# Kernel tuning notes

Measured on AMD Instinct MI355X. Metric: run time of the kernel, lower is better.

The kernel has to match this reference:

```python
"""One inference step of a hybrid streaming encoder layer stack (DEPTH layers).

Each layer uses parallel head groups (Hymba-style) with sandwich RMSNorm:
  hn = RMSNorm(x); z = hn @ w_in  (one combined projection, columns split into
  [rglru gate | rglru input | gmlp u | gmlp v]);
  mixer A: causal depthwise conv (width 4) + RG-LRU over 8 block-diagonal heads, * gelu(gate);
  mixer B: gMLP spatial gating over 4 head groups, chunks of 128 positions, chunk-causal
           (64-frame blocks) masked 128x128 position-mixing matrix per head group;
  per-group output RMSNorm, concat, single output projection w_o, post-RMSNorm, residual add;
  channel mixer: up-projection -> causal depthwise conv (width 3) -> GeGLU -> down-projection,
  pre/post RMSNorm, residual add.

Inputs:
  x_prompt       (BATCH, SEQ, D_MODEL)       first SEQ frames of new streams (positions 0..SEQ-1)
  x_sample       (DEC_BATCH, DEC_SEQ, D_MODEL) next frames of running streams (positions PAST_LEN..)
  state_lru_h    (DEPTH, DEC_BATCH, D_A)     RG-LRU hidden state after PAST_LEN frames
  state_lru_conv (DEPTH, DEC_BATCH, 3, D_A)  last 3 pre-conv RG-LRU input rows
  state_ffn_conv (DEPTH, DEC_BATCH, 2, 2*D_FF) last 2 up-projected FFN rows
  weights with a leading DEPTH axis.
Outputs (tuple):
  y_prompt              (BATCH, SEQ, D_MODEL)
  y_sample              (DEC_BATCH, DEC_SEQ, D_MODEL)
  new_lru_h_prompt      (DEPTH, BATCH, D_A)
  new_lru_conv_prompt   (DEPTH, BATCH, 3, D_A)
  new_ffn_conv_prompt   (DEPTH, BATCH, 2, 2*D_FF)
  new_lru_h_sample      (DEPTH, DEC_BATCH, D_A)
  new_lru_conv_sample   (DEPTH, DEC_BATCH, 3, D_A)
  new_ffn_conv_sample   (DEPTH, DEC_BATCH, 2, 2*D_FF)
  new_gmlp_v_sample     (DEPTH, DEC_BATCH, DEC_SEQ, D_B)  normalised v rows of the new 128-chunk
"""
import jax, jax.numpy as jnp
from jax import lax

D_MODEL = 1024
BATCH = 8
SEQ = 2048
DEPTH = 1
DEC_BATCH = 16
DEC_SEQ = 64

CHUNK = 64
D_MIX = D_MODEL
D_A = D_MIX // 2
D_B = D_MIX - D_A
A_HEADS = 8
A_HEAD_DIM = D_A // A_HEADS
B_HEADS = 4
B_HEAD_DIM = D_B // B_HEADS
GMLP_CHUNK = 128
LRU_CONV = 4
LRU_C = 8.0
D_FF = 3 * D_MODEL
FFN_CONV = 3
D_IN = 2 * D_A + 2 * D_B
EPS = 1e-6


def rmsnorm(x, g):
    xf = x.astype(jnp.float32)
    y = xf * lax.rsqrt(jnp.mean(xf * xf, axis=-1, keepdims=True) + EPS) * g.astype(jnp.float32)
    return y.astype(x.dtype)


def layernorm(x, g, b):
    xf = x.astype(jnp.float32)
    mu = jnp.mean(xf, axis=-1, keepdims=True)
    var = jnp.mean(jnp.square(xf - mu), axis=-1, keepdims=True)
    y = (xf - mu) * lax.rsqrt(var + EPS) * g.astype(jnp.float32) + b.astype(jnp.float32)
    return y.astype(x.dtype)


def causal_dwconv(x, prev, w, b):
    """x (B,T,C), prev (B,K-1,C) earlier rows, w (K,C), b (C). Returns y and new last K-1 rows."""
    k = w.shape[0]
    t = x.shape[1]
    xp = jnp.concatenate([prev.astype(x.dtype), x], axis=1)
    y = b
    for j in range(k):
        y = y + xp[:, j:j + t] * w[j]
    return y.astype(x.dtype), xp[:, xp.shape[1] - (k - 1):]


def rg_lru(x, h0, w_r, b_r, w_i, b_i, lam, reset_first):
    """x (B,T,D_A) conv output, h0 (B,D_A). Per-token linear recurrence via associative scan."""
    bsz, t, _ = x.shape
    xf = x.astype(jnp.float32)
    xh = xf.reshape(bsz, t, A_HEADS, A_HEAD_DIM)
    r = jax.nn.sigmoid(jnp.einsum('bthd,hde->bthe', xh, w_r.astype(jnp.float32)).reshape(bsz, t, D_A) + b_r)
    i = jax.nn.sigmoid(jnp.einsum('bthd,hde->bthe', xh, w_i.astype(jnp.float32)).reshape(bsz, t, D_A) + b_i)
    log_a = -LRU_C * r * jax.nn.softplus(-lam.astype(jnp.float32))
    a = jnp.exp(log_a)
    mult = jnp.sqrt(-jnp.expm1(2.0 * log_a))
    if reset_first:
        mult = mult.at[:, 0].set(1.0)
    bterm = mult * (i * xf)
    bterm = bterm.at[:, 0].add(a[:, 0] * h0.astype(jnp.float32))

    def combine(c1, c2):
        a1, b1 = c1
        a2, b2 = c2
        return a1 * a2, a2 * b1 + b2

    _, h = lax.associative_scan(combine, (a, bterm), axis=1)
    return h.astype(x.dtype), h[:, -1].astype(x.dtype)


def spatial_gate(u, vn, w_s, b_s):
    """u, vn (B,T,D_B); T starts at a 128-chunk boundary; T multiple of 128 or T < 128."""
    bsz, t, _ = vn.shape
    l = min(t, GMLP_CHUNK)
    n = t // l
    vh = vn.reshape(bsz, n, l, B_HEADS, B_HEAD_DIM)
    blk = jnp.arange(l) // CHUNK
    mask = blk[:, None] >= blk[None, :]
    w = jnp.where(mask[None], w_s[:, :l, :l], 0.0)
    s = jnp.einsum('hij,bcjhd->bcihd', w, vh) + b_s[:, :l].T[None, None, :, :, None]
    return (u * s.reshape(bsz, t, D_B)).astype(u.dtype)


def layer(x, h0, conv_prev, ffn_prev, reset_first,
          g_pre1, w_in, w_conv_a, b_conv_a, w_r, b_r, w_i, b_i, lam, g_out_a,
          g_v, b_v, w_s, b_s, g_out_b, w_o, g_post1,
          g_pre2, w_up, w_conv_f, b_conv_f, w_down, g_post2):
    hn = rmsnorm(x, g_pre1)
    z = hn @ w_in
    gate_a = z[..., :D_A]
    xa = z[..., D_A:2 * D_A]
    u = z[..., 2 * D_A:2 * D_A + D_B]
    v = z[..., 2 * D_A + D_B:]
    xa_c, new_conv = causal_dwconv(xa, conv_prev, w_conv_a, b_conv_a)
    h, h_last = rg_lru(xa_c, h0, w_r, b_r, w_i, b_i, lam, reset_first)
    ya = rmsnorm(h * jax.nn.gelu(gate_a), g_out_a)
    vn = layernorm(v, g_v, b_v)
    yb = rmsnorm(spatial_gate(u, vn, w_s, b_s), g_out_b)
    mix = jnp.concatenate([ya, yb], axis=-1) @ w_o
    x = x + rmsnorm(mix, g_post1)
    hn2 = rmsnorm(x, g_pre2)
    up = hn2 @ w_up
    upc, new_ffn = causal_dwconv(up, ffn_prev, w_conv_f, b_conv_f)
    f = (jax.nn.gelu(upc[..., :D_FF]) * upc[..., D_FF:]) @ w_down
    x = x + rmsnorm(f, g_post2)
    return x, h_last, new_conv, new_ffn, vn


def setup_inputs(seed: int = 0) -> dict:
    key = jax.random.key(seed)
    ks = iter(jax.random.split(key, 40))
    nrm = lambda shape, s: jax.random.normal(next(ks), shape, jnp.float32) * s
    gain = lambda shape: 1.0 + nrm(shape, 0.05)
    a_base = jax.random.uniform(next(ks), (DEPTH, D_A), jnp.float32, 0.9, 0.999)
    a_root = a_base ** (1.0 / LRU_C)
    lam = jnp.log(a_root) - jnp.log1p(-a_root)
    return {
        "x_prompt": nrm((BATCH, SEQ, D_MODEL), 1.0),
        "x_sample": nrm((DEC_BATCH, DEC_SEQ, D_MODEL), 1.0),
        "state_lru_h": nrm((DEPTH, DEC_BATCH, D_A), 0.5),
        "state_lru_conv": nrm((DEPTH, DEC_BATCH, LRU_CONV - 1, D_A), 1.0),
        "state_ffn_conv": nrm((DEPTH, DEC_BATCH, FFN_CONV - 1, 2 * D_FF), 1.0),
        "g_pre1": gain((DEPTH, D_MODEL)),
        "w_in": nrm((DEPTH, D_MODEL, D_IN), D_MODEL ** -0.5),
        "w_conv_a": nrm((DEPTH, LRU_CONV, D_A), LRU_CONV ** -0.5),
        "b_conv_a": nrm((DEPTH, D_A), 0.02),
        "w_r": nrm((DEPTH, A_HEADS, A_HEAD_DIM, A_HEAD_DIM), A_HEAD_DIM ** -0.5),
        "b_r": nrm((DEPTH, D_A), 0.02),
        "w_i": nrm((DEPTH, A_HEADS, A_HEAD_DIM, A_HEAD_DIM), A_HEAD_DIM ** -0.5),
        "b_i": nrm((DEPTH, D_A), 0.02),
        "lam": lam,
        "g_out_a": gain((DEPTH, D_A)),
        "g_v": gain((DEPTH, D_B)),
        "b_v": nrm((DEPTH, D_B), 0.02),
        "w_s": nrm((DEPTH, B_HEADS, GMLP_CHUNK, GMLP_CHUNK), GMLP_CHUNK ** -0.5),
        "b_s": gain((DEPTH, B_HEADS, GMLP_CHUNK)),
        "g_out_b": gain((DEPTH, D_B)),
        "w_o": nrm((DEPTH, D_MIX, D_MODEL), D_MIX ** -0.5),
        "g_post1": gain((DEPTH, D_MODEL)),
        "g_pre2": gain((DEPTH, D_MODEL)),
        "w_up": nrm((DEPTH, D_MODEL, 2 * D_FF), D_MODEL ** -0.5),
        "w_conv_f": nrm((DEPTH, FFN_CONV, 2 * D_FF), FFN_CONV ** -0.5),
        "b_conv_f": nrm((DEPTH, 2 * D_FF), 0.02),
        "w_down": nrm((DEPTH, D_FF, D_MODEL), D_FF ** -0.5),
        "g_post2": gain((DEPTH, D_MODEL)),
    }


def reference(x_prompt, x_sample, state_lru_h, state_lru_conv, state_ffn_conv,
              g_pre1, w_in, w_conv_a, b_conv_a, w_r, b_r, w_i, b_i, lam, g_out_a,
              g_v, b_v, w_s, b_s, g_out_b, w_o, g_post1,
              g_pre2, w_up, w_conv_f, b_conv_f, w_down, g_post2):
    bp = x_prompt.shape[0]
    xp, xs = x_prompt, x_sample
    hp_l, cp_l, fp_l, hs_l, cs_l, fs_l, vs_l = [], [], [], [], [], [], []
    for l in range(DEPTH):
        w = (g_pre1[l], w_in[l], w_conv_a[l], b_conv_a[l], w_r[l], b_r[l], w_i[l], b_i[l], lam[l],
             g_out_a[l], g_v[l], b_v[l], w_s[l], b_s[l], g_out_b[l], w_o[l], g_post1[l],
             g_pre2[l], w_up[l], w_conv_f[l], b_conv_f[l], w_down[l], g_post2[l])
        h0_p = jnp.zeros((bp, D_A), xp.dtype)
        conv0_p = jnp.zeros((bp, LRU_CONV - 1, D_A), xp.dtype)
        ffn0_p = jnp.zeros((bp, FFN_CONV - 1, 2 * D_FF), xp.dtype)
        xp, hp, cp, fp, _ = layer(xp, h0_p, conv0_p, ffn0_p, True, *w)
        xs, hs, cs, fs, vs = layer(xs, state_lru_h[l], state_lru_conv[l], state_ffn_conv[l], False, *w)
        hp_l.append(hp); cp_l.append(cp); fp_l.append(fp)
        hs_l.append(hs); cs_l.append(cs); fs_l.append(fs); vs_l.append(vs)
    return (xp, xs,
            jnp.stack(hp_l), jnp.stack(cp_l), jnp.stack(fp_l),
            jnp.stack(hs_l), jnp.stack(cs_l), jnp.stack(fs_l), jnp.stack(vs_l))
```

## Files before the change

kernel.hip:

```cpp
#include <hip/hip_runtime.h>
#include <cstdio>
#include <cstdint>
namespace pg8 {
#define PG8_LAS __attribute__((address_space(3)))
typedef unsigned short bf16_t;
typedef short bf16x8 __attribute__((ext_vector_type(8)));
typedef float f32x4 __attribute__((ext_vector_type(4)));
typedef unsigned u32x4 __attribute__((ext_vector_type(4)));
constexpr int BM = 256, BK = 64, HALF = 128, HTB = HALF * BK * 2  , STAGE_BYTES = 8 * HTB, NXCD = 8, WGM = 8;

__host__ __device__ __forceinline__ int lds_byte(int r, int c) { const int st = (r >> 4) * 2 + (c >> 5), rr = r & 15, cc = c & 31, ob = rr * 64 + cc * 2; return st * 1024 + (ob ^ (((ob >> 9) & 1) << 5)); }
__host__ __device__ __forceinline__ void stage_rc(int b, int& R, int& C) { const int st = b / 1024, sb = b % 1024, swz = sb ^ (((sb >> 9) & 1) << 5); R = (st >> 1) * 16 + swz / 64; C = (st & 1) * 32 + (swz % 64) / 2; }
__host__ __device__ __forceinline__ int perm32(int rho) { const int n = rho >> 4, i = rho & 15; return 8 * (i >> 2) + 4 * n + (i & 3); }

struct Unit { int pm, pn; };
struct Gemm { const bf16_t* A; const bf16_t* Bt; int M, N, K; };

struct StaticOrder {
    int nM, nN, nwg, G, c;
    __host__ __device__ void init(int M, int N, int G_, int c_) { nM = M / BM; nN = N / BM; nwg = nM * nN; G = G_; c = c_; }
    __host__ __device__ bool next(int i, Unit& u) const {
        const long L = (long)i * G + c; if (L >= nwg) return false;
        int wgid = (int)L; { const int q = nwg / NXCD, r = nwg % NXCD, xcd = wgid % NXCD, off = wgid / NXCD; wgid = (xcd < r ? xcd * (q + 1) : r * (q + 1) + (xcd - r) * q) + off; }
        const int nig = WGM * nN, gid = wgid / nig, fm = gid * WGM, gsz = (nM - fm) < WGM ? (nM - fm) : WGM;
        u.pm = fm + ((wgid % nig) % gsz); u.pn = (wgid % nig) / gsz; return true;
    }
    __device__ __forceinline__ void a_ready(const Unit&) const {}
    __device__ __forceinline__ void done(const Unit&) const {}
};

__device__ __forceinline__ unsigned cvt_pk_bf16(float lo, float hi) { unsigned r; asm volatile("v_cvt_pk_bf16_f32 %0, %1, %2" : "=v"(r) : "v"(lo), "v"(hi)); return r; }
typedef float f32x2 __attribute__((ext_vector_type(2)));
__device__ __forceinline__ f32x2 gelu_pk(f32x2 v) {
    const f32x2 av = __builtin_elementwise_abs(v), d = av * 0.2316418882f + 1.0f;
    f32x2 t; t.x = __builtin_amdgcn_rcpf(d.x); t.y = __builtin_amdgcn_rcpf(d.y);
    f32x2 q = t * 0.5307027145f + (-0.7265760135f); q = q * t + 0.7107068705f; q = q * t + (-0.142248368f); q = q * t + 0.127414796f; q = q * t;
    const f32x2 s = (v * v) * (-0.72134752044f);
    f32x2 e; e.x = __builtin_amdgcn_exp2f(s.x); e.y = __builtin_amdgcn_exp2f(s.y);
    const f32x2 m = v * (q * e), r = v - m;
    f32x2 o; o.x = v.x < 0.f ? m.x : r.x; o.y = v.y < 0.f ? m.y : r.y; return o;
}

template <int ACT  > struct EpiBf16 {
    static constexpr bool PERM = true, AFTER_DRAIN = false; static_assert(ACT == 0 || ACT == 1, "EpiBf16: ACT is 0 (none) or 1 (gelu_pk)");
    bf16_t* O; int ldc; const float* bias; int split_cols; size_t split_stride; float scale0;
    __device__ __forceinline__ void operator()(const f32x4 (&acc)[2][2][4][2], const Unit& u, int wr, int wc, int fr, int fq) const {
        const int row0 = u.pm * BM + wr * 64 + fr; int colt = u.pn * BM; bf16_t* base = O;
        float sc = 1.f; if (split_cols) { const int t = colt / split_cols; base += (size_t)t * split_stride; colt -= t * split_cols; if (t == 0) sc = scale0; }
        const int col0 = colt + wc * 32 + 8 * fq, bcol0 = u.pn * BM + wc * 32 + 8 * fq;
        f32x4 bv[2][2];
#pragma unroll
        for (int bj = 0; bj < 2; ++bj)
#pragma unroll
            for (int n = 0; n < 2; ++n) bv[bj][n] = bias ? *(const f32x4*)(bias + bcol0 + bj * HALF + 4 * n) : (f32x4){0.f, 0.f, 0.f, 0.f};
#pragma unroll
        for (int ai = 0; ai < 2; ++ai)
#pragma unroll
            for (int m = 0; m < 4; ++m) { bf16_t* rowp = base + (size_t)(row0 + ai * HALF + m * 16) * ldc + col0;
#pragma unroll
                for (int bj = 0; bj < 2; ++bj) { f32x4 v0 = acc[ai][bj][m][0] + bv[bj][0], v1 = acc[ai][bj][m][1] + bv[bj][1];
                    if (ACT == 1) { f32x2 a = gelu_pk((f32x2){v0[0], v0[1]}), b = gelu_pk((f32x2){v0[2], v0[3]}), c = gelu_pk((f32x2){v1[0], v1[1]}), d = gelu_pk((f32x2){v1[2], v1[3]});
                        v0 = (f32x4){a.x, a.y, b.x, b.y}; v1 = (f32x4){c.x, c.y, d.x, d.y}; }
                    v0 = v0 * sc; v1 = v1 * sc; u32x4 w; w.x = cvt_pk_bf16(v0[0], v0[1]); w.y = cvt_pk_bf16(v0[2], v0[3]); w.z = cvt_pk_bf16(v1[0], v1[1]); w.w = cvt_pk_bf16(v1[2], v1[3]);
                    *(u32x4*)(rowp + bj * HALF) = w; } }
    }
};
struct EpiF32 {
    static constexpr bool PERM = false, AFTER_DRAIN = false;
    float* C; int ldc; const float* bias;
    __device__ __forceinline__ void operator()(const f32x4 (&acc)[2][2][4][2], const Unit& u, int wr, int wc, int fr, int fq) const {
        const int row0 = u.pm * BM + wr * 64 + fr, col0 = u.pn * BM + wc * 32 + 4 * fq;
        f32x4 bv[2][2];
#pragma unroll
        for (int bj = 0; bj < 2; ++bj)
#pragma unroll
            for (int n = 0; n < 2; ++n) bv[bj][n] = bias ? *(const f32x4*)(bias + col0 + bj * HALF + n * 16) : (f32x4){0.f, 0.f, 0.f, 0.f};
#pragma unroll
        for (int ai = 0; ai < 2; ++ai)
#pragma unroll
            for (int m = 0; m < 4; ++m) { float* rowp = C + (size_t)(row0 + ai * HALF + m * 16) * ldc + col0;
#pragma unroll
                for (int bj = 0; bj < 2; ++bj)
#pragma unroll
                    for (int n = 0; n < 2; ++n) *(f32x4*)(rowp + bj * HALF + n * 16) = acc[ai][bj][m][n] + bv[bj][n]; }
    }
};
__device__ __forceinline__ float dpp_shr1(float old, float src) { return __builtin_bit_cast(float, __builtin_amdgcn_update_dpp(__builtin_bit_cast(int, old), __builtin_bit_cast(int, src), 0x111, 0xf, 0xf, false)); }
__device__ __forceinline__ float dpp_shr2(float old, float src) { return __builtin_bit_cast(float, __builtin_amdgcn_update_dpp(__builtin_bit_cast(int, old), __builtin_bit_cast(int, src), 0x112, 0xf, 0xf, false)); }
__device__ __forceinline__ float dpp_ror1(float src) { return __builtin_bit_cast(float, __builtin_amdgcn_update_dpp(0, __builtin_bit_cast(int, src), 0x121, 0xf, 0xf, false)); }
__device__ __forceinline__ float dpp_ror2(float src) { return __builtin_bit_cast(float, __builtin_amdgcn_update_dpp(0, __builtin_bit_cast(int, src), 0x122, 0xf, 0xf, false)); }
__device__ __forceinline__ float gelu_tanh(float x) {
    const float t = x * x, inner = x * (2.302208198f + 0.102943240f * t);
    return x * __builtin_amdgcn_rcpf(1.0f + __builtin_amdgcn_exp2f(-inner));
}
__device__ __forceinline__ f32x4 bf4_to_f4(const bf16_t* p) { const unsigned long long w = *(const unsigned long long*)p;
    return (f32x4){__builtin_bit_cast(float, (unsigned)(w << 16)), __builtin_bit_cast(float, (unsigned)w & 0xffff0000u), __builtin_bit_cast(float, (unsigned)(w >> 32) << 16), __builtin_bit_cast(float, (unsigned)(w >> 32) & 0xffff0000u)}; }

struct EpiConvGeglu {
    static constexpr bool PERM = true, AFTER_DRAIN = false;
    bf16_t* HB;
    const bf16_t* UB;
    const float* state;
    const float* wcv;
    const float* bcv;
    float* out_p;
    float* out_s;
    __device__ __forceinline__ void operator()(const f32x4 (&acc)[2][2][4][2], const Unit& u, int wr, int wc, int fr, int fq) const {
        const int cgb = u.pn * 128 + wc * 32 + 8 * fq;
        const int npb = u.pn * 256 + wc * 32 + 8 * fq;
#pragma unroll
        for (int n = 0; n < 2; ++n) {
            const int cg = cgb + 4 * n;
            const f32x4 w0g = *(const f32x4*)(wcv + cg), w1g = *(const f32x4*)(wcv + 6144 + cg), w2g = *(const f32x4*)(wcv + 12288 + cg), bg = *(const f32x4*)(bcv + cg);
            const f32x4 w0v = *(const f32x4*)(wcv + 3072 + cg), w1v = *(const f32x4*)(wcv + 6144 + 3072 + cg), w2v = *(const f32x4*)(wcv + 12288 + 3072 + cg), bv = *(const f32x4*)(bcv + 3072 + cg);
#pragma unroll
            for (int ai = 0; ai < 2; ++ai) {
                const int r0 = u.pm * BM + ai * HALF + wr * 64;
                f32x4 c1g, c2g, c1v, c2v;
                if (r0 >= 16384) { const float* st = state + (size_t)((r0 - 16384) >> 6) * 2 * 6144;
                    c2g = *(const f32x4*)(st + cg); c1g = *(const f32x4*)(st + 6144 + cg); c2v = *(const f32x4*)(st + 3072 + cg); c1v = *(const f32x4*)(st + 6144 + 3072 + cg); }
                else if ((r0 & 2047) == 0) { c1g = c2g = c1v = c2v = (f32x4){0.f, 0.f, 0.f, 0.f}; }
                else { const bf16_t* ub = UB + (size_t)(2 * (r0 >> 6)) * 6144 + npb + 4 * n;
                    c2g = bf4_to_f4(ub); c1g = bf4_to_f4(ub + 6144); c2v = bf4_to_f4(ub + 128); c1v = bf4_to_f4(ub + 6144 + 128); }
#pragma unroll
                for (int m = 0; m < 4; ++m) {
                    const f32x4 xg = acc[ai][0][m][n], xv = acc[ai][1][m][n];
                    f32x4 o1g, o2g, o1v, o2v;
                    if (m == 0) { o1g = c1g; o1v = c1v; o2g = (fr == 0) ? c2g : c1g; o2v = (fr == 0) ? c2v : c1v; }
                    else { const f32x4 pg = acc[ai][0][m > 0 ? m - 1 : 0][n], pv = acc[ai][1][m > 0 ? m - 1 : 0][n];
#pragma unroll
                        for (int e = 0; e < 4; ++e) { o1g[e] = dpp_ror1(pg[e]); o2g[e] = dpp_ror2(pg[e]); o1v[e] = dpp_ror1(pv[e]); o2v[e] = dpp_ror2(pv[e]); } }
                    float res[4];
#pragma unroll
                    for (int e = 0; e < 4; ++e) {
                        const float g1 = dpp_shr1(o1g[e], xg[e]), g2 = dpp_shr2(o2g[e], xg[e]);
                        const float v1 = dpp_shr1(o1v[e], xv[e]), v2 = dpp_shr2(o2v[e], xv[e]);
                        const float cgv = bg[e] + w0g[e] * g2 + w1g[e] * g1 + w2g[e] * xg[e];
                        const float cvv = bv[e] + w0v[e] * v2 + w1v[e] * v1 + w2v[e] * xv[e];
                        res[e] = gelu_tanh(cgv) * cvv;
                    }
                    typedef unsigned u32x2v __attribute__((ext_vector_type(2)));
                    u32x2v w; w.x = cvt_pk_bf16(res[0], res[1]); w.y = cvt_pk_bf16(res[2], res[3]);
                    *(u32x2v*)(HB + (size_t)(r0 + 16 * m + fr) * 3072 + cg) = w;
                }
                const bool smp = r0 >= 16384;
                if ((smp || (((r0 + 64) & 2047) == 0)) && fr >= 14) {
                    float* o = (smp ? out_s + (size_t)((r0 - 16384) >> 6) * 2 * 6144 : out_p + (size_t)(r0 >> 11) * 2 * 6144) + (fr - 14) * 6144;
                    *(f32x4*)(o + cg) = acc[ai][0][3][n]; *(f32x4*)(o + 3072 + cg) = acc[ai][1][3][n];
                }
            }
        }
    }
};
template <class Epi, class Sched, bool ALIGN_EPI = false, bool SP2 = false>
__device__ __forceinline__ void gemm_phase(PG8_LAS unsigned char* lds, const Gemm g, const Sched& S, const Epi& E) {
    const int tid = threadIdx.x, wid = __builtin_amdgcn_readfirstlane(tid >> 6), lane = tid & 63, wr = wid >> 2, wc = wid & 3, fr = lane & 15, fq = lane >> 4;
    const int K = g.K, nt = K / BK;
    unsigned voffA[2], voffB[2];
#pragma unroll
    for (int i = 0; i < 2; ++i) { int R, C; stage_rc(tid * 16 + i * 8192, R, C); const int Rb = Epi::PERM ? ((R & ~31) + perm32(R & 31)) : R;
        voffA[i] = (unsigned)(R * K + C) * 2u; voffB[i] = (unsigned)(Rb * K + C) * 2u; }
    const size_t kstep = (size_t)(BK * 2);
    const size_t hstep = (size_t)HALF * K * 2;
    const size_t tstep = 2 * hstep;
    const unsigned ldsw = (unsigned)wid * 1024u;
    const int aoff = lds_byte(wr * 64 + fr, fq * 8), boff = lds_byte(wc * 32 + fr, fq * 8);
#define PG8_SA(b, h) (((b) * 2 + (h)) * HTB)
#define PG8_SB(b, h) ((4 + (b) * 2 + (h)) * HTB)
#define PG8_STAGE(bufoff, gbase, voff) do { _Pragma("unroll") for (int _i = 0; _i < 2; ++_i) \
        __builtin_amdgcn_global_load_lds((const unsigned*)((const char*)(gbase) + (voff)[_i]), (PG8_LAS unsigned*)(lds + (bufoff) + ldsw + _i * 8192), 16, 0, 0); } while (0)
#define PG8_LDA(dst, b, h) do { _Pragma("unroll") for (int m = 0; m < 4; ++m) _Pragma("unroll") for (int k = 0; k < 2; ++k) dst[m][k] = *(const PG8_LAS bf16x8*)(lds + PG8_SA(b, h) + aoff + m * 2048 + k * 1024); } while (0)
#define PG8_LDB(dst, b, h) do { _Pragma("unroll") for (int n = 0; n < 2; ++n) _Pragma("unroll") for (int k = 0; k < 2; ++k) dst[n][k] = *(const PG8_LAS bf16x8*)(lds + PG8_SB(b, h) + boff + n * 2048 + k * 1024); } while (0)
#define PG8_MMA(ai, bj, At, Bt) do { __builtin_amdgcn_s_setprio(1); _Pragma("unroll") for (int m = 0; m < 4; ++m) _Pragma("unroll") for (int n = 0; n < 2; ++n) _Pragma("unroll") for (int k = 0; k < 2; ++k) \
        acc[ai][bj][m][n] = __builtin_amdgcn_mfma_f32_16x16x32_bf16(Bt[n][k], At[m][k], acc[ai][bj][m][n], 0, 0, 0); __builtin_amdgcn_s_setprio(0); } while (0)
#define PG8_WAIT_V(n) asm volatile("s_waitcnt vmcnt(" #n ")" ::: "memory")
#define PG8_WAIT_L(n) asm volatile("s_waitcnt lgkmcnt(" #n ")" ::: "memory")
#define PG8_BAR __builtin_amdgcn_s_barrier()
#define PG8_SCHED __builtin_amdgcn_sched_barrier(0)
    Unit cur, nxt; int ui = 0;
    if (!S.next(0, cur)) return;
    f32x4 acc[2][2][4][2];
#pragma unroll
    for (int a = 0; a < 2; ++a)
#pragma unroll
        for (int b = 0; b < 2; ++b)
#pragma unroll
            for (int m = 0; m < 4; ++m)
#pragma unroll
                for (int n = 0; n < 2; ++n) acc[a][b][m][n] = (f32x4){0.f, 0.f, 0.f, 0.f};
    bf16x8 At[4][2], B0[2][2], B1[2][2];
    const char* cA = (const char*)g.A + (size_t)cur.pm * tstep; const char* cB = (const char*)g.Bt + (size_t)cur.pn * tstep;
    S.a_ready(cur);
    if constexpr (SP2) {
        PG8_STAGE(PG8_SB(0, 0), cB, voffB); PG8_STAGE(PG8_SB(0, 1), cB + hstep, voffB); PG8_STAGE(PG8_SA(0, 0), cA, voffA); PG8_STAGE(PG8_SA(0, 1), cA + hstep, voffA);
        if (wr == 1) PG8_BAR;
        PG8_WAIT_V(2); PG8_BAR;
        PG8_STAGE(PG8_SB(1, 0), cB + kstep, voffB); PG8_STAGE(PG8_SA(1, 0), cA + kstep, voffA); PG8_STAGE(PG8_SB(1, 1), cB + hstep + kstep, voffB);
        PG8_WAIT_V(6); PG8_BAR;
    } else {
        PG8_STAGE(PG8_SB(0, 0), cB, voffB); PG8_STAGE(PG8_SA(0, 0), cA, voffA); PG8_STAGE(PG8_SB(0, 1), cB + hstep, voffB); PG8_STAGE(PG8_SA(0, 1), cA + hstep, voffA);
        if (wr == 1) PG8_BAR;
        PG8_WAIT_V(4); PG8_BAR;
        PG8_STAGE(PG8_SB(1, 0), cB + kstep, voffB); PG8_STAGE(PG8_SA(1, 0), cA + kstep, voffA); PG8_STAGE(PG8_SB(1, 1), cB + hstep + kstep, voffB);
        PG8_WAIT_V(6); PG8_BAR;
    }
    for (;;) {
        const bool has_next = S.next(ui + 1, nxt);
        const char* nA = has_next ? (const char*)g.A + (size_t)nxt.pm * tstep : cA; const char* nB = has_next ? (const char*)g.Bt + (size_t)nxt.pn * tstep : cB;
        for (int t = 0; t < nt; t += 2) {
            const bool last = (t == nt - 2);
            const char* a1 = cA + (size_t)(t + 1) * kstep;
            const char* a2 = last ? nA : cA + (size_t)(t + 2) * kstep; const char* b2 = last ? nB : cB + (size_t)(t + 2) * kstep;
            const char* a3 = a2 + kstep; const char* b3 = b2 + kstep;
            if (last && has_next) S.a_ready(nxt);
            if constexpr (SP2) {
            PG8_LDB(B0, 0, 0); PG8_LDB(B1, 0, 1); PG8_SCHED; PG8_LDA(At, 0, 0); PG8_STAGE(PG8_SA(1, 1), a1 + hstep, voffA);
            PG8_WAIT_V(8); PG8_WAIT_L(0); PG8_BAR; PG8_MMA(0, 0, At, B0); PG8_MMA(0, 1, At, B1); PG8_BAR; PG8_SCHED;
            PG8_LDA(At, 0, 1); PG8_STAGE(PG8_SB(0, 0), b2, voffB); PG8_STAGE(PG8_SB(0, 1), b2 + hstep, voffB); PG8_STAGE(PG8_SA(0, 0), a2, voffA);
            PG8_WAIT_V(8); PG8_WAIT_L(0); PG8_BAR; PG8_MMA(1, 0, At, B0); PG8_MMA(1, 1, At, B1); PG8_BAR; PG8_SCHED;
            PG8_LDB(B0, 1, 0); PG8_LDB(B1, 1, 1); PG8_SCHED; PG8_LDA(At, 1, 0); PG8_STAGE(PG8_SA(0, 1), a2 + hstep, voffA);
            PG8_WAIT_V(8); PG8_WAIT_L(0); PG8_BAR; PG8_MMA(0, 0, At, B0); PG8_MMA(0, 1, At, B1); PG8_BAR; PG8_SCHED;
            PG8_LDA(At, 1, 1); PG8_STAGE(PG8_SB(1, 0), b3, voffB); PG8_STAGE(PG8_SB(1, 1), b3 + hstep, voffB); PG8_STAGE(PG8_SA(1, 0), a3, voffA);
            PG8_WAIT_V(8); PG8_WAIT_L(0); PG8_BAR; PG8_MMA(1, 0, At, B0); PG8_MMA(1, 1, At, B1); PG8_BAR; PG8_SCHED;
            } else {
            PG8_LDB(B0, 0, 0); PG8_SCHED; PG8_LDA(At, 0, 0); PG8_STAGE(PG8_SA(1, 1), a1 + hstep, voffA);
            PG8_WAIT_L(8); PG8_BAR; PG8_WAIT_L(0); PG8_MMA(0, 0, At, B0); PG8_BAR; PG8_SCHED;
            PG8_LDB(B1, 0, 1); PG8_STAGE(PG8_SB(0, 0), b2, voffB);
            PG8_BAR; PG8_WAIT_L(0); PG8_MMA(0, 1, At, B1); PG8_BAR;
            PG8_LDA(At, 0, 1); PG8_STAGE(PG8_SA(0, 0), a2, voffA);
            PG8_BAR; PG8_WAIT_L(0); PG8_MMA(1, 0, At, B0); PG8_BAR; PG8_SCHED;
            PG8_STAGE(PG8_SB(0, 1), b2 + hstep, voffB);
            PG8_WAIT_V(6); PG8_BAR; PG8_MMA(1, 1, At, B1); PG8_BAR;
            PG8_LDB(B0, 1, 0); PG8_SCHED; PG8_LDA(At, 1, 0); PG8_STAGE(PG8_SA(0, 1), a2 + hstep, voffA);
            PG8_WAIT_L(8); PG8_BAR; PG8_WAIT_L(0); PG8_MMA(0, 0, At, B0); PG8_BAR; PG8_SCHED;
            PG8_LDB(B1, 1, 1); PG8_STAGE(PG8_SB(1, 0), b3, voffB);
            PG8_BAR; PG8_WAIT_L(0); PG8_MMA(0, 1, At, B1); PG8_BAR;
            PG8_LDA(At, 1, 1); PG8_STAGE(PG8_SA(1, 0), a3, voffA);
            PG8_BAR; PG8_WAIT_L(0); PG8_MMA(1, 0, At, B0); PG8_BAR; PG8_SCHED;
            PG8_STAGE(PG8_SB(1, 1), b3 + hstep, voffB);
            PG8_WAIT_V(6); PG8_BAR; PG8_MMA(1, 1, At, B1); PG8_BAR;
            }
        }
        if constexpr (ALIGN_EPI) { if (wr == 0) PG8_BAR; }
        if constexpr (!Epi::AFTER_DRAIN) { E(acc, cur, wr, wc, fr, fq); S.done(cur); }
        if (!has_next) break;
#pragma unroll
        for (int a = 0; a < 2; ++a)
#pragma unroll
            for (int b = 0; b < 2; ++b)
#pragma unroll
                for (int m = 0; m < 4; ++m)
#pragma unroll
                    for (int n = 0; n < 2; ++n) acc[a][b][m][n] = (f32x4){0.f, 0.f, 0.f, 0.f};
        cur = nxt; cA = nA; cB = nB; ++ui;
        if constexpr (ALIGN_EPI) { if (wr == 1) PG8_BAR; }
    }
    PG8_WAIT_V(0);
    if constexpr (!ALIGN_EPI) { if (wr == 0) PG8_BAR; }
    PG8_BAR;
    if constexpr (Epi::AFTER_DRAIN) { E.fused(acc, cur, wr, wc, fr, fq, lds, wid, lane); S.done(cur); }
#undef PG8_SA
#undef PG8_SB
#undef PG8_STAGE
#undef PG8_LDA
#undef PG8_LDB
#undef PG8_MMA
#undef PG8_WAIT_V
#undef PG8_WAIT_L
#undef PG8_BAR
#undef PG8_SCHED
}
}

constexpr int D = 1024, NB = 8, SEQ = 2048, NS = 16, SSEQ = 64, MP = NB * SEQ, M = MP + NS * SSEQ;
constexpr int DA = 512, DB = 512, DIN = 2048, FF = 3072, FF2 = 6144;
constexpr float EPS = 1e-6f;
constexpr size_t O_Y = 0, O_HP = (size_t)M * D, O_CP = O_HP + NB * DA, O_FP = O_CP + NB * 3 * DA, O_HS = O_FP + NB * 2 * FF2, O_CS = O_HS + NS * DA, O_FS = O_CS + NS * 3 * DA, O_VS = O_FS + NS * 2 * FF2,
                 O_END = O_VS + (size_t)NS * SSEQ * DB;
constexpr size_t MiB = 1u << 20;
constexpr size_t WS_CTL = 0, CTL_ZERO_BYTES = 65536;
constexpr size_t WS_WIN = 2 * MiB, WS_WO = 6 * MiB, WS_WUP = 8 * MiB, WS_WDN = 20 * MiB, WS_XN = 26 * MiB, WS_Z = 60 * MiB, WS_MIX = 128 * MiB, WS_HB = 60 * MiB, WS_F = 162 * MiB,
                 WS_XNB = 230 * MiB, WS_UB = 231 * MiB, WS_AGG = 237 * MiB, WS_WRF = 238 * MiB, WS_END = 239 * MiB;
constexpr int LDS_BYTES = 147456;

#define GAS __attribute__((address_space(1)))
#define LAS __attribute__((address_space(3)))
typedef unsigned short bf16;
typedef float f32x4 __attribute__((ext_vector_type(4)));
typedef short bf16x8 __attribute__((ext_vector_type(8)));
typedef unsigned v4u __attribute__((ext_vector_type(4)));
typedef unsigned v2u __attribute__((ext_vector_type(2)));
#define LDS_WAIT() asm volatile("s_waitcnt lgkmcnt(0)" ::: "memory")

__device__ __forceinline__ unsigned f2bf(float f) { unsigned u = __builtin_bit_cast(unsigned, f); return (u + 0x7fffu + ((u >> 16) & 1u)) >> 16; }
__device__ __forceinline__ unsigned pk2(float lo, float hi) { return f2bf(lo) | (f2bf(hi) << 16); }
__device__ __forceinline__ float bf2f(bf16 b) { return __builtin_bit_cast(float, (unsigned)b << 16); }
__device__ __forceinline__ float wave_sum(float v) {
#pragma unroll
    for (int o = 1; o < 64; o <<= 1) v += __shfl_xor(v, o);
    return v;
}
__device__ __forceinline__ float sigmoidf_(float z) { return __builtin_amdgcn_rcpf(1.0f + __builtin_amdgcn_exp2f(-1.4426950408889634f * z)); }

__device__ __forceinline__ void p0_transpose_item(const float* W, int K, int N, bf16* WT, bool up_perm, LAS float* scr, int item, int lane) {
    const int nblk = N / 32, kb = item / nblk, nb = item % nblk, k0 = 64 * kb, n0 = 32 * nb;
#pragma unroll 8
    for (int i = 0; i < 32; ++i) { const int kk = 2 * i + (lane >> 5); scr[kk * 33 + (lane & 31)] = W[(size_t)(k0 + kk) * N + n0 + (lane & 31)]; }
    LDS_WAIT(); asm volatile("" ::: "memory");
    int rb = n0; if (up_perm) { const int hi = n0 >= FF ? 1 : 0, cc = n0 - hi * FF; rb = (cc >> 7) * 256 + hi * 128 + (cc & 127); }
    const int c = lane & 7;
#pragma unroll
    for (int j = 0; j < 4; ++j) { const int n = (lane >> 3) + 8 * j; const LAS float* s = scr + (8 * c) * 33 + n;
        v4u o; o.x = pk2(s[0 * 33], s[1 * 33]); o.y = pk2(s[2 * 33], s[3 * 33]); o.z = pk2(s[4 * 33], s[5 * 33]); o.w = pk2(s[6 * 33], s[7 * 33]);
        *(v4u*)(WT + (size_t)(rb + n) * K + k0 + 8 * c) = o; }
    LDS_WAIT(); asm volatile("" ::: "memory");
}

struct P {
    const float *xp, *xs, *st_h, *st_conv, *st_ffn, *g_pre1, *w_in, *w_conv_a, *b_conv_a, *w_r, *b_r, *w_i, *b_i, *lam, *g_out_a, *g_v, *b_v, *w_s, *b_s, *g_out_b, *w_o, *g_post1, *g_pre2, *w_up,
                *w_conv_f, *b_conv_f, *w_down, *g_post2;
    float* out; unsigned char* ws;
};
__device__ __forceinline__ const float* xrow(const P& p, int m) { return m < MP ? p.xp + (size_t)m * D : p.xs + (size_t)(m - MP) * D; }

__device__ __forceinline__ void row_pre1(const P& p, int m, int lane) {
    const f32x4* xr = (const f32x4*)xrow(p, m) + lane; const f32x4* gr = (const f32x4*)p.g_pre1 + lane;
    f32x4 v[4]; float s = 0.f;
#pragma unroll
    for (int j = 0; j < 4; ++j) { v[j] = xr[64 * j]; s += (v[j].x * v[j].x + v[j].y * v[j].y) + (v[j].z * v[j].z + v[j].w * v[j].w); }
    const float rs = 1.0f / sqrtf(wave_sum(s) * (1.f / D) + EPS);
    unsigned long long* o8 = (unsigned long long*)((bf16*)(p.ws + WS_XN) + (size_t)m * D) + lane;
#pragma unroll
    for (int j = 0; j < 4; ++j) { const f32x4 g = gr[64 * j]; o8[64 * j] = (unsigned long long)pk2(v[j].x * rs * g.x, v[j].y * rs * g.y) | ((unsigned long long)pk2(v[j].z * rs * g.z, v[j].w * rs * g.w) << 32); }
}
__device__ __forceinline__ void row_post1(const P& p, int m, int lane) {
    const f32x4* xr = (const f32x4*)xrow(p, m) + lane; f32x4* yr = (f32x4*)(p.out + O_Y + (size_t)m * D) + lane;
    const f32x4* g1 = (const f32x4*)p.g_post1 + lane; const f32x4* g2 = (const f32x4*)p.g_pre2 + lane;
    f32x4 y[4]; float s = 0.f;
#pragma unroll
    for (int j = 0; j < 4; ++j) { y[j] = yr[64 * j]; s += (y[j].x * y[j].x + y[j].y * y[j].y) + (y[j].z * y[j].z + y[j].w * y[j].w); }
    const float rs = 1.0f / sqrtf(wave_sum(s) * (1.f / D) + EPS); float s2 = 0.f;
#pragma unroll
    for (int j = 0; j < 4; ++j) { y[j] = xr[64 * j] + y[j] * rs * g1[64 * j]; yr[64 * j] = y[j]; s2 += (y[j].x * y[j].x + y[j].y * y[j].y) + (y[j].z * y[j].z + y[j].w * y[j].w); }
    const float rs2 = 1.0f / sqrtf(wave_sum(s2) * (1.f / D) + EPS);
    unsigned long long* o8 = (unsigned long long*)((bf16*)(p.ws + WS_XN) + (size_t)m * D) + lane;
    unsigned long long* b8 = nullptr;
    if (m < MP - 64 && (m & 63) >= 62) b8 = (unsigned long long*)((bf16*)(p.ws + WS_XNB) + (size_t)(2 * ((m >> 6) + 1) + (m & 63) - 62) * D) + lane;
#pragma unroll
    for (int j = 0; j < 4; ++j) { const f32x4 g = g2[64 * j]; const unsigned long long w = (unsigned long long)pk2(y[j].x * rs2 * g.x, y[j].y * rs2 * g.y) | ((unsigned long long)pk2(y[j].z * rs2 * g.z, y[j].w * rs2 * g.w) << 32);
        o8[64 * j] = w; if (b8) b8[64 * j] = w; }
}
__device__ __forceinline__ void row_post2(const P& p, int m, int lane) {
    const f32x4* fr = (const f32x4*)((const float*)(p.ws + WS_F) + (size_t)m * D) + lane; f32x4* yr = (f32x4*)(p.out + O_Y + (size_t)m * D) + lane;
    const f32x4* g1 = (const f32x4*)p.g_post2 + lane;
    f32x4 y[4]; float s = 0.f;
#pragma unroll
    for (int j = 0; j < 4; ++j) { y[j] = fr[64 * j]; s += (y[j].x * y[j].x + y[j].y * y[j].y) + (y[j].z * y[j].z + y[j].w * y[j].w); }
    const float rs = 1.0f / sqrtf(wave_sum(s) * (1.f / D) + EPS);
#pragma unroll
    for (int j = 0; j < 4; ++j) yr[64 * j] = yr[64 * j] + y[j] * rs * g1[64 * j];
}

constexpr int MA_WL = 10752, MA_YS = 8 * MA_WL;
template <bool FINAL>
__device__ __forceinline__ void mixer_a_item(const P& p, LAS unsigned char* lds, int q, int wave, int lane) {
    const bool smp = q >= 256; const int b = q >> 5, cc = q & 31, sidx = q - 256;
    const int row0 = smp ? MP + sidx * SSEQ : b * SEQ + cc * 64;
    const int c = wave * 64 + lane;
    const bf16* Z = (const bf16*)(p.ws + WS_Z);
    float* AGG = (float*)(p.ws + WS_AGG);
    LAS unsigned char* wl = lds + wave * MA_WL;
    LAS bf16* XC = (LAS bf16*)wl;
    LAS float* RB = (LAS float*)(wl + 2560);
    LAS float* IB = (LAS float*)(wl + 2560 + 4096);
    LAS float* YS = (LAS float*)(lds + MA_YS);
    bf16x8 BR[2][4], BI[2][4];
    { const bf16x8* wf = (const bf16x8*)(p.ws + WS_WRF) + (size_t)wave * 8 * 64 + lane;
#pragma unroll
      for (int ks = 0; ks < 2; ++ks)
#pragma unroll
        for (int nt = 0; nt < 4; ++nt) { BR[ks][nt] = wf[(ks * 4 + nt) * 64]; BI[ks][nt] = wf[(size_t)8 * 8 * 64 + (ks * 4 + nt) * 64]; } }
    const float cw0 = p.w_conv_a[c], cw1 = p.w_conv_a[DA + c], cw2 = p.w_conv_a[2 * DA + c], cw3 = p.w_conv_a[3 * DA + c], cb = p.b_conv_a[c];
    const float br = p.b_r[c], bi = p.b_i[c];
    const float m8sp = -8.0f * log1pf(expf(-p.lam[c]));
    float xm3, xm2, xm1, h;
    if (smp) { const float* sc = p.st_conv + (size_t)sidx * 3 * DA; xm3 = sc[c]; xm2 = sc[DA + c]; xm1 = sc[2 * DA + c]; h = FINAL ? p.st_h[(size_t)sidx * DA + c] : 0.f; }
    else if (cc == 0) { xm3 = xm2 = xm1 = 0.f; h = 0.f; }
    else { const bf16* zp = Z + (size_t)(row0 - 3) * DIN + DA + c; xm3 = bf2f(zp[0]); xm2 = bf2f(zp[DIN]); xm1 = bf2f(zp[2 * DIN]); h = 0.f;
        if (FINAL) { const float* ag = AGG + (size_t)(b * 32) * 2 * DA + c; for (int k = 0; k < cc; ++k) h = ag[(size_t)k * 2 * DA] * h + ag[(size_t)k * 2 * DA + DA]; } }
    const bool first = !smp && cc == 0;
    float slog = 0.f;
    bf16* MIX = (bf16*)(p.ws + WS_MIX);
    const f32x4 ga = *(const f32x4*)(p.g_out_a + lane * 8), gb = *(const f32x4*)(p.g_out_a + lane * 8 + 4);
#pragma unroll 1
    for (int sc = 0; sc < 4; ++sc) {
        float xc[16];
        const bf16* zr = Z + (size_t)(row0 + sc * 16) * DIN + c;
#pragma unroll
        for (int tt = 0; tt < 16; ++tt) { const float xin = bf2f(zr[(size_t)tt * DIN + DA]);
            const float v = cb + cw0 * xm3 + cw1 * xm2 + cw2 * xm1 + cw3 * xin; xm3 = xm2; xm2 = xm1; xm1 = xin; xc[tt] = v; XC[tt * 72 + lane] = (bf16)f2bf(v); }
        LDS_WAIT();
        const bf16x8 a0 = *(const LAS bf16x8*)(XC + (lane & 15) * 72 + (lane >> 4) * 8), a1 = *(const LAS bf16x8*)(XC + (lane & 15) * 72 + 32 + (lane >> 4) * 8);
#pragma unroll
        for (int nt = 0; nt < 4; ++nt) { pg8::f32x4 ar = {0.f, 0.f, 0.f, 0.f}, ai = {0.f, 0.f, 0.f, 0.f};
            ar = __builtin_amdgcn_mfma_f32_16x16x32_bf16(a0, BR[0][nt], ar, 0, 0, 0); ar = __builtin_amdgcn_mfma_f32_16x16x32_bf16(a1, BR[1][nt], ar, 0, 0, 0);
            ai = __builtin_amdgcn_mfma_f32_16x16x32_bf16(a0, BI[0][nt], ai, 0, 0, 0); ai = __builtin_amdgcn_mfma_f32_16x16x32_bf16(a1, BI[1][nt], ai, 0, 0, 0);
#pragma unroll
            for (int r = 0; r < 4; ++r) { RB[((lane >> 4) * 4 + r) * 64 + nt * 16 + (lane & 15)] = ar[r]; IB[((lane >> 4) * 4 + r) * 64 + nt * 16 + (lane & 15)] = ai[r]; } }
        LDS_WAIT();
        if (FINAL && sc > 0) __syncthreads();
#pragma unroll
        for (int tt = 0; tt < 16; ++tt) {
            const float rg = sigmoidf_(RB[tt * 64 + lane] + br), ig = sigmoidf_(IB[tt * 64 + lane] + bi);
            const float la = m8sp * rg; const float a = __builtin_amdgcn_exp2f(1.4426950408889634f * la);
            float mult = sqrtf(-expm1f(2.0f * la)); if (first && sc == 0 && tt == 0) mult = 1.0f;
            h = a * h + mult * (ig * xc[tt]); slog += la;
            if (FINAL) { const float g = bf2f(zr[(size_t)tt * DIN]); YS[tt * DA + c] = h * pg8::gelu_tanh(g); }
        }
        LDS_WAIT();
        if (FINAL) {
            __syncthreads();
#pragma unroll
            for (int tj = 0; tj < 2; ++tj) { const int t = wave * 2 + tj;
                const f32x4 va = *(const LAS f32x4*)(YS + t * DA + lane * 8), vb = *(const LAS f32x4*)(YS + t * DA + lane * 8 + 4);
                const float ss = wave_sum((va.x * va.x + va.y * va.y) + (va.z * va.z + va.w * va.w) + (vb.x * vb.x + vb.y * vb.y) + (vb.z * vb.z + vb.w * vb.w));
                const float rs = 1.0f / sqrtf(ss * (1.f / DA) + EPS);
                v4u o; o.x = pk2(va.x * rs * ga.x, va.y * rs * ga.y); o.y = pk2(va.z * rs * ga.z, va.w * rs * ga.w); o.z = pk2(vb.x * rs * gb.x, vb.y * rs * gb.y); o.w = pk2(vb.z * rs * gb.z, vb.w * rs * gb.w);
                *(v4u*)(MIX + (size_t)(row0 + sc * 16 + t) * D + lane * 8) = o; }
            LDS_WAIT();
        }
    }
    if (!FINAL) { AGG[(size_t)q * 2 * DA + c] = expf(slog); AGG[(size_t)q * 2 * DA + DA + c] = h; return; }
    if (smp || cc == 31) {
        float* oh = smp ? p.out + O_HS + (size_t)sidx * DA : p.out + O_HP + (size_t)b * DA; oh[c] = h;
        float* oc = smp ? p.out + O_CS + (size_t)sidx * 3 * DA : p.out + O_CP + (size_t)b * 3 * DA; oc[c] = xm3; oc[DA + c] = xm2; oc[2 * DA + c] = xm1;
    }
    __syncthreads();
}

constexpr int VP = 132;
__device__ __forceinline__ void mixer_b_item(const P& p, LAS unsigned char* lds, int k, int wave, int lane) {
    const bool smp = k >= 128; const int sidx = k - 128; const int L = smp ? 64 : 128; const int row0 = smp ? MP + sidx * SSEQ : k * 128;
    const bf16* Z = (const bf16*)(p.ws + WS_Z);
    LAS bf16* VNt = (LAS bf16*)lds;
    const int RW = L / 8;
    {
    float gv[8], bv[8];
#pragma unroll
    for (int e = 0; e < 8; ++e) { gv[e] = p.g_v[e * 64 + lane]; bv[e] = p.b_v[e * 64 + lane]; }
#pragma unroll 1
    for (int jj = 0; jj < RW; ++jj) { const int j = wave * RW + jj; const bf16* zr = Z + (size_t)(row0 + j) * DIN + 3 * DA;
        float v[8]; float s = 0.f;
#pragma unroll
        for (int e = 0; e < 8; ++e) { v[e] = bf2f(zr[e * 64 + lane]); s += v[e]; }
        const float mu = wave_sum(s) * (1.f / DB); float s2 = 0.f;
#pragma unroll
        for (int e = 0; e < 8; ++e) { v[e] -= mu; s2 += v[e] * v[e]; }
        const float rstd = 1.0f / sqrtf(wave_sum(s2) * (1.f / DB) + EPS);
#pragma unroll
        for (int e = 0; e < 8; ++e) { const float vn = v[e] * rstd * gv[e] + bv[e]; VNt[(e * 64 + lane) * VP + j] = (bf16)f2bf(vn);
            if (smp) p.out[O_VS + ((size_t)sidx * SSEQ + j) * DB + e * 64 + lane] = vn; }
    }
    }
    __syncthreads();
    if (wave * 16 < L) {
        const int i0 = wave * 16, nks = (smp || i0 < 64) ? 2 : 4;
        const int il = lane & 15, kg = lane >> 4; const int row = row0 + i0 + il;
        bf16* MIX = (bf16*)(p.ws + WS_MIX);
        float ss = 0.f, rs = 0.f;
#pragma unroll 1
        for (int pass = 0; pass < 2; ++pass) {
#pragma unroll 1
            for (int hh = 0; hh < 4; ++hh) {
                bf16x8 wf[4];
#pragma unroll
                for (int ks = 0; ks < 4; ++ks) { wf[ks] = (bf16x8){0, 0, 0, 0, 0, 0, 0, 0};
                    if (ks < nks) { const float* wp = p.w_s + ((size_t)hh * 128 + i0 + il) * 128 + ks * 32 + kg * 8; const f32x4 w0 = *(const f32x4*)wp, w1 = *(const f32x4*)(wp + 4);
                        wf[ks][0] = (short)f2bf(w0.x); wf[ks][1] = (short)f2bf(w0.y); wf[ks][2] = (short)f2bf(w0.z); wf[ks][3] = (short)f2bf(w0.w);
                        wf[ks][4] = (short)f2bf(w1.x); wf[ks][5] = (short)f2bf(w1.y); wf[ks][6] = (short)f2bf(w1.z); wf[ks][7] = (short)f2bf(w1.w); } }
                const float bs = p.b_s[hh * 128 + i0 + il];
#pragma unroll 2
                for (int dt = 0; dt < 8; ++dt) { pg8::f32x4 a = {0.f, 0.f, 0.f, 0.f};
#pragma unroll
                    for (int ks = 0; ks < 4; ++ks) if (ks < nks) { const LAS bf16* vp = VNt + (hh * 128 + dt * 16 + il) * VP + ks * 32 + kg * 8;
                        typedef short s16x4 __attribute__((ext_vector_type(4)));
                        const s16x4 lo = *(const LAS s16x4*)vp, hi = *(const LAS s16x4*)(vp + 4);
                        const bf16x8 af = {lo[0], lo[1], lo[2], lo[3], hi[0], hi[1], hi[2], hi[3]};
                        a = __builtin_amdgcn_mfma_f32_16x16x32_bf16(af, wf[ks], a, 0, 0, 0); }
                    const int d0 = hh * 128 + dt * 16 + kg * 4; const pg8::f32x4 u4 = pg8::bf4_to_f4(Z + (size_t)row * DIN + 2 * DA + d0);
                    const pg8::f32x4 yv = u4 * (a + bs);
                    if (pass == 0) ss += (yv[0] * yv[0] + yv[1] * yv[1]) + (yv[2] * yv[2] + yv[3] * yv[3]);
                    else { const f32x4 g = *(const f32x4*)(p.g_out_b + d0);
                        v2u o; o.x = pk2(yv[0] * rs * g.x, yv[1] * rs * g.y); o.y = pk2(yv[2] * rs * g.z, yv[3] * rs * g.w);
                        *(v2u*)(MIX + (size_t)row * D + DA + d0) = o; }
                }
            }
            if (pass == 0) { ss += __shfl_xor(ss, 16); ss += __shfl_xor(ss, 32); rs = 1.0f / sqrtf(ss * (1.f / DB) + EPS); }
        }
    }
    __syncthreads();
}


#define XB_TMO      128
#define XB_XCNT(j)  (256  + 64 * (j))
#define XB_XSUB(j)  (1280 + 64 * (j))
#define XB_XGEN(j)  (2304 + 64 * (j))
#define XB_TOP      3328
#define XB_TOPGEN   3392
#define XCD_BAR_WORDS 3456
#define XB_SPIN_CAP (1u << 18)

__device__ __forceinline__ unsigned xb_ld(unsigned* p)              { return __hip_atomic_load(p, __ATOMIC_RELAXED, __HIP_MEMORY_SCOPE_AGENT); }
__device__ __forceinline__ unsigned xb_add(unsigned* p, unsigned v) { return __hip_atomic_fetch_add(p, v, __ATOMIC_RELAXED, __HIP_MEMORY_SCOPE_AGENT); }
__device__ __forceinline__ unsigned xb_xcc_id() { return (unsigned)__builtin_amdgcn_s_getreg((3 << 11) | 20) & 0xFu; }
#define XB_SPIN(cond, bar) do { unsigned _sp = 0; while (cond) { __builtin_amdgcn_s_sleep(1); \
    if ((++_sp & 255u) == 0u) { if (xb_ld(&(bar)[XB_TMO])) break; if (_sp > XB_SPIN_CAP) { atomicAdd(&(bar)[XB_TMO], 1u); break; } } } } while (0)

struct XcdBarrier {
    unsigned* bar; unsigned x;
    volatile LAS unsigned* st;
};

__device__ __forceinline__ XcdBarrier xcd_barrier_post(unsigned* bar, volatile LAS unsigned* st) {
    XcdBarrier b; b.bar = bar; b.x = xb_xcc_id(); b.st = st;
    if (threadIdx.x == 0) (void)xb_add(&bar[XB_XCNT(b.x)], 1u);
    return b;
}
__device__ __forceinline__ void xcd_barrier_complete(unsigned* bar, unsigned x, unsigned& nloc, unsigned& nx) {
    const unsigned G = gridDim.x * gridDim.y * gridDim.z;
    unsigned sum, cnt, mine, sp = 0u;
    for (;;) {
        sum = 0u; cnt = 0u; mine = 0u;
#pragma unroll
        for (unsigned j = 0; j < 16; ++j) { const unsigned c = xb_ld(&bar[XB_XCNT(j)]); sum += c; cnt += (c > 0u) ? 1u : 0u; mine = (j == x) ? c : mine; }
        if (sum == G) break;
        __builtin_amdgcn_s_sleep(1);
        if ((++sp & 255u) == 0u) { if (xb_ld(&bar[XB_TMO])) break; if (sp > XB_SPIN_CAP) { atomicAdd(&bar[XB_TMO], 1u); break; } }
    }
    nloc = mine > 0u ? mine : 1u; nx = cnt > 0u ? cnt : 1u;
}

__device__ __forceinline__ void xcd_barrier(const XcdBarrier& b) {
    asm volatile("s_waitcnt vmcnt(0)" ::: "memory");
    __syncthreads();
    if (threadIdx.x == 0) {
        unsigned* bar = b.bar;
        __builtin_amdgcn_s_waitcnt(0);
        unsigned nloc = b.st[0], nx = b.st[1];
        if (nloc == 0u) { xcd_barrier_complete(bar, b.x, nloc, nx); b.st[0] = nloc; b.st[1] = nx; }
        const unsigned old = xb_add(&bar[XB_XSUB(b.x)], 1u);
        const unsigned gen = old / nloc;
        if (old + 1u == (gen + 1u) * nloc) {
            __builtin_amdgcn_fence(__ATOMIC_RELEASE, "agent");
            asm volatile("s_waitcnt vmcnt(0)" ::: "memory");
            const unsigned og = xb_add(&bar[XB_TOP], 1u);
            const unsigned tg = og / nx;
            if (og + 1u == (tg + 1u) * nx) xb_add(&bar[XB_TOPGEN], 1u);
            else XB_SPIN(xb_ld(&bar[XB_TOPGEN]) == tg, bar);
            __builtin_amdgcn_fence(__ATOMIC_ACQUIRE, "agent");
            xb_add(&bar[XB_XGEN(b.x)], 1u);
            asm volatile("s_waitcnt vmcnt(0)" ::: "memory");
        } else {
            XB_SPIN(xb_ld(&bar[XB_XGEN(b.x)]) == gen, bar);
            __builtin_amdgcn_fence(__ATOMIC_ACQUIRE, "agent");
            asm volatile("s_waitcnt vmcnt(0)" ::: "memory");
        }
    }
    __syncthreads();
}

struct Args { const float* in[28]; float* out; unsigned char* ws; int ph_lo, ph_hi; };
constexpr int NPH = 10;
__global__ void __launch_bounds__(512, 2) fwd(Args args) {
    extern __shared__ __attribute__((aligned(16))) unsigned char lds_raw[];
    LAS unsigned char* lds = (LAS unsigned char*)lds_raw;
    const int tid = threadIdx.x, lane = tid & 63, wave = __builtin_amdgcn_readfirstlane(tid >> 6);
    const int G = gridDim.x, bx = blockIdx.x;
    const int gw = bx * 8 + wave, NGW = G * 8;
    P p;
    p.xp = args.in[0]; p.xs = args.in[1]; p.st_h = args.in[2]; p.st_conv = args.in[3]; p.st_ffn = args.in[4]; p.g_pre1 = args.in[5]; p.w_in = args.in[6]; p.w_conv_a = args.in[7]; p.b_conv_a = args.in[8];
    p.w_r = args.in[9]; p.b_r = args.in[10]; p.w_i = args.in[11]; p.b_i = args.in[12]; p.lam = args.in[13]; p.g_out_a = args.in[14]; p.g_v = args.in[15]; p.b_v = args.in[16]; p.w_s = args.in[17]; p.b_s = args.in[18];
    p.g_out_b = args.in[19]; p.w_o = args.in[20]; p.g_post1 = args.in[21]; p.g_pre2 = args.in[22]; p.w_up = args.in[23]; p.w_conv_f = args.in[24]; p.b_conv_f = args.in[25]; p.w_down = args.in[26]; p.g_post2 = args.in[27];
    p.out = args.out; p.ws = args.ws;
    unsigned char* ws = args.ws;
    bf16 *Wt_in = (bf16*)(ws + WS_WIN), *Wt_o = (bf16*)(ws + WS_WO), *Wt_up = (bf16*)(ws + WS_WUP), *Wt_dn = (bf16*)(ws + WS_WDN);
    bf16 *XN = (bf16*)(ws + WS_XN), *Zb = (bf16*)(ws + WS_Z), *MIX = (bf16*)(ws + WS_MIX), *HB = (bf16*)(ws + WS_HB), *XNB = (bf16*)(ws + WS_XNB), *UB = (bf16*)(ws + WS_UB);
    float* Fb = (float*)(ws + WS_F);
    const int lo = args.ph_lo, hi = args.ph_hi;
    volatile LAS unsigned* MISC = (volatile LAS unsigned*)(lds + LDS_BYTES - 64);
    if (tid < 16) MISC[tid] = 0u;
    __syncthreads();
    XcdBarrier bar = xcd_barrier_post((unsigned*)(ws + WS_CTL) + 1024, MISC);
#ifndef PHASE_MASK
#define PHASE_MASK 0x3ff
#endif
#define IN(k) ((((PHASE_MASK) >> (k)) & 1) && lo <= (k) && (k) < hi)
#ifndef SYNC_REPS
#define SYNC_REPS 1
#endif
#ifndef MIX_REPS
#define MIX_REPS 1
#endif
#define SEAM(k) do { if (IN(k) && IN((k) + 1)) { for (int r_ = 0; r_ < SYNC_REPS; ++r_) xcd_barrier(bar); } } while (0)

    if (IN(0)) {
        LAS float* scr = (LAS float*)(lds + wave * 16384);
        constexpr int I_IN = (D / 64) * (DIN / 32), I_O = (D / 64) * (D / 32), I_UP = (D / 64) * (FF2 / 32), I_DN = (FF / 64) * (D / 32);
        for (int it = gw; it < I_IN + I_O + I_UP + I_DN; it += NGW) { int r = it;
            if (r < I_IN) { p0_transpose_item(p.w_in, D, DIN, Wt_in, false, scr, r, lane); continue; } r -= I_IN;
            if (r < I_O) { p0_transpose_item(p.w_o, D, D, Wt_o, false, scr, r, lane); continue; } r -= I_O;
            if (r < I_UP) { p0_transpose_item(p.w_up, D, FF2, Wt_up, true, scr, r, lane); continue; } r -= I_UP;
            p0_transpose_item(p.w_down, FF, D, Wt_dn, false, scr, r, lane); }
        for (int idx = bx * 512 + tid; idx < 2 * 8 * 8 * 64 * 8; idx += G * 512) { const int j = idx & 7, ln = (idx >> 3) & 63, f = (idx >> 9) & 7, hh = (idx >> 12) & 7, mat = idx >> 15;
            const int d = (f >> 2) * 32 + (ln >> 4) * 8 + j, e = (f & 3) * 16 + (ln & 15);
            ((bf16*)(ws + WS_WRF))[idx] = (bf16)f2bf((mat ? p.w_i : p.w_r)[(size_t)hh * 4096 + d * 64 + e]); }
        for (int m = gw; m < M; m += NGW) row_pre1(p, m, lane);
        __syncthreads();
    }
    SEAM(0);
    if (IN(1)) { pg8::Gemm g{XN, Wt_in, M, DIN, D}; pg8::StaticOrder S; S.init(M, DIN, G, bx);
        pg8::EpiBf16<0> E{Zb, DIN, nullptr, 0, 0, 1.f};
        pg8::gemm_phase<pg8::EpiBf16<0>, pg8::StaticOrder, true, true>(lds, g, S, E); }
    SEAM(1);
    for (int rep_ = 0; rep_ < MIX_REPS; ++rep_) {
    if (IN(2)) { for (int it = bx; it < NB * 31; it += G) { const int q = (it / 31) * 32 + it % 31; mixer_a_item<false>(p, lds, q, wave, lane); } }
    SEAM(2);
    if (IN(3)) { for (int it = bx; it < 272 + 144; it += G) { if (it < 272) mixer_a_item<true>(p, lds, it, wave, lane); else mixer_b_item(p, lds, it - 272, wave, lane); } }
    SEAM(3);
    }
    if (IN(4)) { pg8::Gemm g{MIX, Wt_o, M, D, D}; pg8::StaticOrder S; S.init(M, D, G, bx);
        pg8::EpiF32 E{p.out + O_Y, D, nullptr};
        pg8::gemm_phase<pg8::EpiF32, pg8::StaticOrder, true, true>(lds, g, S, E); }
    SEAM(4);
    if (IN(5)) { for (int m = gw; m < M; m += NGW) row_post1(p, m, lane); }
    SEAM(5);
    if (IN(6)) { pg8::Gemm g{XNB, Wt_up, 512, FF2, D}; pg8::StaticOrder S; S.init(512, FF2, G, bx);
        pg8::EpiBf16<0> E{UB, FF2, nullptr, 0, 0, 1.f};
        pg8::gemm_phase<pg8::EpiBf16<0>, pg8::StaticOrder, true, true>(lds, g, S, E); }
    SEAM(6);
    if (IN(7)) { pg8::Gemm g{XN, Wt_up, M, FF2, D}; pg8::StaticOrder S; S.init(M, FF2, G, bx);
        pg8::EpiConvGeglu E{HB, UB, p.st_ffn, p.w_conv_f, p.b_conv_f, p.out + O_FP, p.out + O_FS};
        pg8::gemm_phase<pg8::EpiConvGeglu, pg8::StaticOrder, true, true>(lds, g, S, E); }
    SEAM(7);
    if (IN(8)) { pg8::Gemm g{HB, Wt_dn, M, D, FF}; pg8::StaticOrder S; S.init(M, D, G, bx);
        pg8::EpiF32 E{Fb, D, nullptr};
        pg8::gemm_phase<pg8::EpiF32, pg8::StaticOrder, true, true>(lds, g, S, E); }
    SEAM(8);
    if (IN(9)) { for (int m = gw; m < M; m += NGW) row_post2(p, m, lane); }
#undef IN
#undef SEAM
}

extern "C" void kernel_launch(void* const* d_in, const int* in_sizes, int n_in, void* d_out, int out_size, void* d_ws, size_t ws_size, hipStream_t stream) {
    static int grid = 0;
    if (grid == 0) {
        if (n_in != 28 || (size_t)out_size != O_END || ws_size < WS_END) { fprintf(stderr, "kernel_launch: unexpected shapes: n_in %d out %d ws %zu\n", n_in, out_size, ws_size); grid = -1; return; }
        int dev = 0, cus = 0, per_cu = 0;
        if (hipGetDevice(&dev) != hipSuccess || hipDeviceGetAttribute(&cus, hipDeviceAttributeMultiprocessorCount, dev) != hipSuccess) { grid = -1; return; }
        if (hipFuncSetAttribute((const void*)fwd, hipFuncAttributeMaxDynamicSharedMemorySize, LDS_BYTES) != hipSuccess) { fprintf(stderr, "kernel_launch: hipFuncSetAttribute failed\n"); grid = -1; return; }
        if (hipOccupancyMaxActiveBlocksPerMultiprocessor(&per_cu, (const void*)fwd, 512, LDS_BYTES) != hipSuccess || per_cu < 1) { fprintf(stderr, "kernel_launch: occupancy query failed (%d)\n", per_cu); (void)hipGetLastError(); per_cu = 1; }
        grid = cus * 1;
        if (grid > 256) grid = 256;
    }
    if (grid < 0) return;
    if (hipMemsetAsync((char*)d_ws + WS_CTL, 0, CTL_ZERO_BYTES, stream) != hipSuccess) { fprintf(stderr, "kernel_launch: memset failed\n"); return; }
    Args a{};
    for (int i = 0; i < 28; ++i) a.in[i] = (const float*)d_in[i];
    a.out = (float*)d_out; a.ws = (unsigned char*)d_ws; a.ph_lo = 0; a.ph_hi = NPH;
    void* kargs[] = {&a};
    const hipError_t e = hipLaunchCooperativeKernel((const void*)fwd, dim3(grid), dim3(512), kargs, LDS_BYTES, stream);
    if (e != hipSuccess) fprintf(stderr, "kernel_launch: cooperative launch failed: %s (grid %d)\n", hipGetErrorString(e), grid);
}
```

Baseline: 866.4 us.

## Split-K the small sample-stream GEMM tiles and batch row-norm passes

Adds a ComboOrder schedule that runs the prompt tiles as before, then gives the 1024 sample rows split-K work units (4 or 8 K-slices) that write fp32 partials, which later row passes reduce. The goal is to fill idle workgroups on the tail of the in, out and down projections. It also reworks the RMSNorm row kernels to handle two rows per wave, precomputes bf16 MFMA fragments for the gMLP mixing weights, and restructures mixer loops with prefetching and LDS-staged gains. The cost is extra partial-sum traffic and workspace, plus more register pressure.

```diff
diff --git a/kernel.hip b/kernel.hip
--- a/kernel.hip
+++ b/kernel.hip
@@ -13,22 +13,34 @@
 __host__ __device__ __forceinline__ void stage_rc(int b, int& R, int& C) { const int st = b / 1024, sb = b % 1024, swz = sb ^ (((sb >> 9) & 1) << 5); R = (st >> 1) * 16 + swz / 64; C = (st & 1) * 32 + (swz % 64) / 2; }
 __host__ __device__ __forceinline__ int perm32(int rho) { const int n = rho >> 4, i = rho & 15; return 8 * (i >> 2) + 4 * n + (i & 3); }
 
-struct Unit { int pm, pn; };
-struct Gemm { const bf16_t* A; const bf16_t* Bt; int M, N, K; };
+struct Unit { int pm, pn, k0, ks, nt; };
+struct Gemm { const bf16_t* A; const bf16_t* Bt; int M, N, K, ld; };
 
 struct StaticOrder {
-    int nM, nN, nwg, G, c;
-    __host__ __device__ void init(int M, int N, int G_, int c_) { nM = M / BM; nN = N / BM; nwg = nM * nN; G = G_; c = c_; }
+    int nM, nN, nwg, G, c, nt;
+    __host__ __device__ void init(int M, int N, int Kc, int G_, int c_) { nM = M / BM; nN = N / BM; nwg = nM * nN; G = G_; c = c_; nt = Kc / BK; }
     __host__ __device__ bool next(int i, Unit& u) const {
         const long L = (long)i * G + c; if (L >= nwg) return false;
         int wgid = (int)L; { const int q = nwg / NXCD, r = nwg % NXCD, xcd = wgid % NXCD, off = wgid / NXCD; wgid = (xcd < r ? xcd * (q + 1) : r * (q + 1) + (xcd - r) * q) + off; }
         const int nig = WGM * nN, gid = wgid / nig, fm = gid * WGM, gsz = (nM - fm) < WGM ? (nM - fm) : WGM;
-        u.pm = fm + ((wgid % nig) % gsz); u.pn = (wgid % nig) / gsz; return true;
+        u.pm = fm + ((wgid % nig) % gsz); u.pn = (wgid % nig) / gsz; u.k0 = 0; u.ks = 0; u.nt = nt; return true;
     }
     __device__ __forceinline__ void a_ready(const Unit&) const {}
     __device__ __forceinline__ void done(const Unit&) const {}
 };
 
+struct ComboOrder {
+    StaticOrder st; int nst, pm0, nP, nN2, nS, ntS;
+    __host__ __device__ void init(int M, int N, int K, int G_, int c_, int pm0_, int nP_, int nS_) { st.init(M, N, K, G_, c_); nst = c_ < st.nwg ? (st.nwg - c_ + G_ - 1) / G_ : 0;
+        pm0 = pm0_; nP = nP_; nN2 = N / BM; nS = nS_; ntS = K / BK / nS_; }
+    __host__ __device__ bool next(int i, Unit& u) const {
+        if (i < nst) return st.next(i, u);
+        const int c = st.c; if (i > nst || c >= nP * nN2 * nS) return false;
+        u.ks = c % nS; u.pn = (c / nS) % nN2; u.pm = pm0 + c / (nS * nN2); u.k0 = u.ks * ntS * BK; u.nt = ntS; return true;
+    }
+    __device__ __forceinline__ void a_ready(const Unit&) const {}
+    __device__ __forceinline__ void done(const Unit&) const {}
+};
 __device__ __forceinline__ unsigned cvt_pk_bf16(float lo, float hi) { unsigned r; asm volatile("v_cvt_pk_bf16_f32 %0, %1, %2" : "=v"(r) : "v"(lo), "v"(hi)); return r; }
 typedef float f32x2 __attribute__((ext_vector_type(2)));
 __device__ __forceinline__ f32x2 gelu_pk(f32x2 v) {
@@ -67,9 +79,9 @@
 };
 struct EpiF32 {
     static constexpr bool PERM = false, AFTER_DRAIN = false;
-    float* C; int ldc; const float* bias;
+    float* C; int ldc; const float* bias; int pm0; float* C1; size_t ks_stride;
     __device__ __forceinline__ void operator()(const f32x4 (&acc)[2][2][4][2], const Unit& u, int wr, int wc, int fr, int fq) const {
-        const int row0 = u.pm * BM + wr * 64 + fr, col0 = u.pn * BM + wc * 32 + 4 * fq;
+        const bool sp = u.pm >= pm0; const int row0 = (sp ? u.pm - pm0 : u.pm) * BM + wr * 64 + fr, col0 = u.pn * BM + wc * 32 + 4 * fq; float* C = sp ? C1 + (size_t)u.ks * ks_stride : this->C;
         f32x4 bv[2][2];
 #pragma unroll
         for (int bj = 0; bj < 2; ++bj)
@@ -152,10 +164,36 @@
         }
     }
 };
+
+struct EpiZ {
+    static constexpr bool PERM = true, AFTER_DRAIN = false;
+    bf16_t* O; int ldc; float* C1; size_t ks_stride;
+    __device__ __forceinline__ void operator()(const f32x4 (&acc)[2][2][4][2], const Unit& u, int wr, int wc, int fr, int fq) const {
+        const int col0 = u.pn * BM + wc * 32 + 8 * fq;
+        if (u.pm < 64) { const int row0 = u.pm * BM + wr * 64 + fr;
+#pragma unroll
+            for (int ai = 0; ai < 2; ++ai)
+#pragma unroll
+                for (int m = 0; m < 4; ++m) { bf16_t* rowp = O + (size_t)(row0 + ai * HALF + m * 16) * ldc + col0;
+#pragma unroll
+                    for (int bj = 0; bj < 2; ++bj) { const f32x4 v0 = acc[ai][bj][m][0], v1 = acc[ai][bj][m][1];
+                        u32x4 w; w.x = cvt_pk_bf16(v0[0], v0[1]); w.y = cvt_pk_bf16(v0[2], v0[3]); w.z = cvt_pk_bf16(v1[0], v1[1]); w.w = cvt_pk_bf16(v1[2], v1[3]);
+                        *(u32x4*)(rowp + bj * HALF) = w; } }
+        } else { float* C = C1 + (size_t)u.ks * ks_stride; const int row0 = (u.pm - 64) * BM + wr * 64 + fr;
+#pragma unroll
+            for (int ai = 0; ai < 2; ++ai)
+#pragma unroll
+                for (int m = 0; m < 4; ++m) { float* rowp = C + (size_t)(row0 + ai * HALF + m * 16) * ldc + col0;
+#pragma unroll
+                    for (int bj = 0; bj < 2; ++bj) { *(f32x4*)(rowp + bj * HALF) = acc[ai][bj][m][0]; *(f32x4*)(rowp + bj * HALF + 4) = acc[ai][bj][m][1]; } }
+        }
+    }
+};
 template <class Epi, class Sched, bool ALIGN_EPI = false, bool SP2 = false>
 __device__ __forceinline__ void gemm_phase(PG8_LAS unsigned char* lds, const Gemm g, const Sched& S, const Epi& E) {
-    const int tid = threadIdx.x, wid = __builtin_amdgcn_readfirstlane(tid >> 6), lane = tid & 63, wr = wid >> 2, wc = wid & 3, fr = lane & 15, fq = lane >> 4;
-    const int K = g.K, nt = K / BK;
+    int tid_ = threadIdx.x; asm volatile("" : "+v"(tid_));
+    const int tid = tid_, wid = __builtin_amdgcn_readfirstlane(tid >> 6), lane = tid & 63, wr = wid >> 2, wc = wid & 3, fr = lane & 15, fq = lane >> 4;
+    const int K = g.ld;
     unsigned voffA[2], voffB[2];
 #pragma unroll
     for (int i = 0; i < 2; ++i) { int R, C; stage_rc(tid * 16 + i * 8192, R, C); const int Rb = Epi::PERM ? ((R & ~31) + perm32(R & 31)) : R;
@@ -189,7 +227,7 @@
 #pragma unroll
                 for (int n = 0; n < 2; ++n) acc[a][b][m][n] = (f32x4){0.f, 0.f, 0.f, 0.f};
     bf16x8 At[4][2], B0[2][2], B1[2][2];
-    const char* cA = (const char*)g.A + (size_t)cur.pm * tstep; const char* cB = (const char*)g.Bt + (size_t)cur.pn * tstep;
+    const char* cA = (const char*)g.A + (size_t)cur.pm * tstep + (size_t)cur.k0 * 2; const char* cB = (const char*)g.Bt + (size_t)cur.pn * tstep + (size_t)cur.k0 * 2;
     S.a_ready(cur);
     if constexpr (SP2) {
         PG8_STAGE(PG8_SB(0, 0), cB, voffB); PG8_STAGE(PG8_SB(0, 1), cB + hstep, voffB); PG8_STAGE(PG8_SA(0, 0), cA, voffA); PG8_STAGE(PG8_SA(0, 1), cA + hstep, voffA);
@@ -206,7 +244,8 @@
     }
     for (;;) {
         const bool has_next = S.next(ui + 1, nxt);
-        const char* nA = has_next ? (const char*)g.A + (size_t)nxt.pm * tstep : cA; const char* nB = has_next ? (const char*)g.Bt + (size_t)nxt.pn * tstep : cB;
+        const char* nA = has_next ? (const char*)g.A + (size_t)nxt.pm * tstep + (size_t)nxt.k0 * 2 : cA; const char* nB = has_next ? (const char*)g.Bt + (size_t)nxt.pn * tstep + (size_t)nxt.k0 * 2 : cB;
+        const int nt = cur.nt;
         for (int t = 0; t < nt; t += 2) {
             const bool last = (t == nt - 2);
             const char* a1 = cA + (size_t)(t + 1) * kstep;
@@ -280,7 +319,9 @@
 constexpr size_t MiB = 1u << 20;
 constexpr size_t WS_CTL = 0, CTL_ZERO_BYTES = 65536;
 constexpr size_t WS_WIN = 2 * MiB, WS_WO = 6 * MiB, WS_WUP = 8 * MiB, WS_WDN = 20 * MiB, WS_XN = 26 * MiB, WS_Z = 60 * MiB, WS_MIX = 128 * MiB, WS_HB = 60 * MiB, WS_F = 162 * MiB,
-                 WS_XNB = 230 * MiB, WS_UB = 231 * MiB, WS_AGG = 237 * MiB, WS_WRF = 238 * MiB, WS_END = 239 * MiB;
+                 WS_XNB = 230 * MiB, WS_UB = 231 * MiB, WS_AGG = 237 * MiB, WS_WRF = 238 * MiB, WS_WSF = 238 * MiB + 262144  , WS_END = 239 * MiB,
+                 WS_ZP = 162 * MiB  , WS_YP = 162 * MiB  ,
+                 WS_FP = 26 * MiB  , WS_UBP = 162 * MiB  ;
 constexpr int LDS_BYTES = 147456;
 
 #define GAS __attribute__((address_space(1)))
@@ -304,7 +345,7 @@
 
 __device__ __forceinline__ void p0_transpose_item(const float* W, int K, int N, bf16* WT, bool up_perm, LAS float* scr, int item, int lane) {
     const int nblk = N / 32, kb = item / nblk, nb = item % nblk, k0 = 64 * kb, n0 = 32 * nb;
-#pragma unroll 8
+#pragma unroll
     for (int i = 0; i < 32; ++i) { const int kk = 2 * i + (lane >> 5); scr[kk * 33 + (lane & 31)] = W[(size_t)(k0 + kk) * N + n0 + (lane & 31)]; }
     LDS_WAIT(); asm volatile("" ::: "memory");
     int rb = n0; if (up_perm) { const int hi = n0 >= FF ? 1 : 0, cc = n0 - hi * FF; rb = (cc >> 7) * 256 + hi * 128 + (cc & 127); }
@@ -323,47 +364,96 @@
 };
 __device__ __forceinline__ const float* xrow(const P& p, int m) { return m < MP ? p.xp + (size_t)m * D : p.xs + (size_t)(m - MP) * D; }
 
-__device__ __forceinline__ void row_pre1(const P& p, int m, int lane) {
-    const f32x4* xr = (const f32x4*)xrow(p, m) + lane; const f32x4* gr = (const f32x4*)p.g_pre1 + lane;
-    f32x4 v[4]; float s = 0.f;
-#pragma unroll
-    for (int j = 0; j < 4; ++j) { v[j] = xr[64 * j]; s += (v[j].x * v[j].x + v[j].y * v[j].y) + (v[j].z * v[j].z + v[j].w * v[j].w); }
-    const float rs = 1.0f / sqrtf(wave_sum(s) * (1.f / D) + EPS);
-    unsigned long long* o8 = (unsigned long long*)((bf16*)(p.ws + WS_XN) + (size_t)m * D) + lane;
-#pragma unroll
-    for (int j = 0; j < 4; ++j) { const f32x4 g = gr[64 * j]; o8[64 * j] = (unsigned long long)pk2(v[j].x * rs * g.x, v[j].y * rs * g.y) | ((unsigned long long)pk2(v[j].z * rs * g.z, v[j].w * rs * g.w) << 32); }
-}
-__device__ __forceinline__ void row_post1(const P& p, int m, int lane) {
-    const f32x4* xr = (const f32x4*)xrow(p, m) + lane; f32x4* yr = (f32x4*)(p.out + O_Y + (size_t)m * D) + lane;
+template <int R> __device__ __forceinline__ void wave_sum_n(float (&v)[R]) {
+#pragma unroll
+    for (int o = 1; o < 64; o <<= 1) {
+#pragma unroll
+        for (int r = 0; r < R; ++r) v[r] += __shfl_xor(v[r], o); }
+}
+__device__ __forceinline__ float sumsq4(const f32x4 v) { return (v.x * v.x + v.y * v.y) + (v.z * v.z + v.w * v.w); }
+__device__ __forceinline__ unsigned long long pk4(const f32x4 v) { return (unsigned long long)pk2(v.x, v.y) | ((unsigned long long)pk2(v.z, v.w) << 32); }
+template <int R> __device__ __forceinline__ void rows_pre1(const P& p, int m0, int lane) {
+    const f32x4* gr = (const f32x4*)p.g_pre1 + lane;
+    f32x4 v[R][4]; float s[R];
+#pragma unroll
+    for (int r = 0; r < R; ++r) { const f32x4* xr = (const f32x4*)xrow(p, m0 + r) + lane;
+#pragma unroll
+        for (int j = 0; j < 4; ++j) v[r][j] = xr[64 * j]; }
+#pragma unroll
+    for (int r = 0; r < R; ++r) { s[r] = 0.f;
+#pragma unroll
+        for (int j = 0; j < 4; ++j) s[r] += sumsq4(v[r][j]); }
+    wave_sum_n<R>(s);
+    f32x4 g[4];
+#pragma unroll
+    for (int j = 0; j < 4; ++j) g[j] = gr[64 * j];
+#pragma unroll
+    for (int r = 0; r < R; ++r) { const float rs = 1.0f / sqrtf(s[r] * (1.f / D) + EPS);
+        unsigned long long* o8 = (unsigned long long*)((bf16*)(p.ws + WS_XN) + (size_t)(m0 + r) * D) + lane;
+#pragma unroll
+        for (int j = 0; j < 4; ++j) o8[64 * j] = pk4(v[r][j] * rs * g[j]); }
+}
+template <int R> __device__ __forceinline__ void rows_post1(const P& p, int m0, int lane) {
     const f32x4* g1 = (const f32x4*)p.g_post1 + lane; const f32x4* g2 = (const f32x4*)p.g_pre2 + lane;
-    f32x4 y[4]; float s = 0.f;
-#pragma unroll
-    for (int j = 0; j < 4; ++j) { y[j] = yr[64 * j]; s += (y[j].x * y[j].x + y[j].y * y[j].y) + (y[j].z * y[j].z + y[j].w * y[j].w); }
-    const float rs = 1.0f / sqrtf(wave_sum(s) * (1.f / D) + EPS); float s2 = 0.f;
-#pragma unroll
-    for (int j = 0; j < 4; ++j) { y[j] = xr[64 * j] + y[j] * rs * g1[64 * j]; yr[64 * j] = y[j]; s2 += (y[j].x * y[j].x + y[j].y * y[j].y) + (y[j].z * y[j].z + y[j].w * y[j].w); }
-    const float rs2 = 1.0f / sqrtf(wave_sum(s2) * (1.f / D) + EPS);
-    unsigned long long* o8 = (unsigned long long*)((bf16*)(p.ws + WS_XN) + (size_t)m * D) + lane;
-    unsigned long long* b8 = nullptr;
-    if (m < MP - 64 && (m & 63) >= 62) b8 = (unsigned long long*)((bf16*)(p.ws + WS_XNB) + (size_t)(2 * ((m >> 6) + 1) + (m & 63) - 62) * D) + lane;
-#pragma unroll
-    for (int j = 0; j < 4; ++j) { const f32x4 g = g2[64 * j]; const unsigned long long w = (unsigned long long)pk2(y[j].x * rs2 * g.x, y[j].y * rs2 * g.y) | ((unsigned long long)pk2(y[j].z * rs2 * g.z, y[j].w * rs2 * g.w) << 32);
-        o8[64 * j] = w; if (b8) b8[64 * j] = w; }
-}
-__device__ __forceinline__ void row_post2(const P& p, int m, int lane) {
-    const f32x4* fr = (const f32x4*)((const float*)(p.ws + WS_F) + (size_t)m * D) + lane; f32x4* yr = (f32x4*)(p.out + O_Y + (size_t)m * D) + lane;
+    f32x4 y[R][4], x[R][4]; float s[R];
+#pragma unroll
+    for (int r = 0; r < R; ++r) { const int m = m0 + r; const f32x4* xr = (const f32x4*)xrow(p, m) + lane; const f32x4* yr = (const f32x4*)(p.out + O_Y + (size_t)m * D) + lane;
+#pragma unroll
+        for (int j = 0; j < 4; ++j) { x[r][j] = xr[64 * j];
+            if (m < MP) y[r][j] = yr[64 * j];
+            else { const f32x4* yp = (const f32x4*)((const float*)(p.ws + WS_YP) + (size_t)(m - MP) * D) + lane + 64 * j; y[r][j] = (yp[0] + yp[262144]) + (yp[2 * 262144] + yp[3 * 262144]); } } }
+#pragma unroll
+    for (int r = 0; r < R; ++r) { s[r] = 0.f;
+#pragma unroll
+        for (int j = 0; j < 4; ++j) s[r] += sumsq4(y[r][j]); }
+    wave_sum_n<R>(s);
+    f32x4 gg[4];
+#pragma unroll
+    for (int j = 0; j < 4; ++j) gg[j] = g1[64 * j];
+    float s2[R];
+#pragma unroll
+    for (int r = 0; r < R; ++r) { const float rs = 1.0f / sqrtf(s[r] * (1.f / D) + EPS); f32x4* yr = (f32x4*)(p.out + O_Y + (size_t)(m0 + r) * D) + lane; s2[r] = 0.f;
+#pragma unroll
+        for (int j = 0; j < 4; ++j) { y[r][j] = x[r][j] + y[r][j] * rs * gg[j]; yr[64 * j] = y[r][j]; s2[r] += sumsq4(y[r][j]); } }
+    wave_sum_n<R>(s2);
+#pragma unroll
+    for (int j = 0; j < 4; ++j) gg[j] = g2[64 * j];
+#pragma unroll
+    for (int r = 0; r < R; ++r) { const int m = m0 + r; const float rs2 = 1.0f / sqrtf(s2[r] * (1.f / D) + EPS);
+        unsigned long long* o8 = (unsigned long long*)((bf16*)(p.ws + WS_XN) + (size_t)m * D) + lane;
+        unsigned long long* b8 = nullptr;
+        if (m < MP - 64 && (m & 63) >= 62) b8 = (unsigned long long*)((bf16*)(p.ws + WS_XNB) + (size_t)(2 * ((m >> 6) + 1) + (m & 63) - 62) * D) + lane;
+#pragma unroll
+        for (int j = 0; j < 4; ++j) { const unsigned long long w = pk4(y[r][j] * rs2 * gg[j]); o8[64 * j] = w; if (b8) b8[64 * j] = w; } }
+}
+template <int R> __device__ __forceinline__ void rows_post2(const P& p, int m0, int lane) {
     const f32x4* g1 = (const f32x4*)p.g_post2 + lane;
-    f32x4 y[4]; float s = 0.f;
-#pragma unroll
-    for (int j = 0; j < 4; ++j) { y[j] = fr[64 * j]; s += (y[j].x * y[j].x + y[j].y * y[j].y) + (y[j].z * y[j].z + y[j].w * y[j].w); }
-    const float rs = 1.0f / sqrtf(wave_sum(s) * (1.f / D) + EPS);
-#pragma unroll
-    for (int j = 0; j < 4; ++j) yr[64 * j] = yr[64 * j] + y[j] * rs * g1[64 * j];
+    f32x4 y[R][4], x[R][4]; float s[R];
+#pragma unroll
+    for (int r = 0; r < R; ++r) { const int m = m0 + r; const f32x4* fr = (const f32x4*)((const float*)(p.ws + WS_F) + (size_t)m * D) + lane; const f32x4* yr = (const f32x4*)(p.out + O_Y + (size_t)m * D) + lane;
+#pragma unroll
+        for (int j = 0; j < 4; ++j) { x[r][j] = yr[64 * j];
+            if (m < MP) y[r][j] = fr[64 * j];
+            else { const f32x4* fp = (const f32x4*)((const float*)(p.ws + WS_FP) + (size_t)(m - MP) * D) + lane + 64 * j;
+                y[r][j] = ((fp[0] + fp[262144]) + (fp[2 * 262144] + fp[3 * 262144])) + ((fp[4 * 262144] + fp[5 * 262144]) + (fp[6 * 262144] + fp[7 * 262144])); } } }
+#pragma unroll
+    for (int r = 0; r < R; ++r) { s[r] = 0.f;
+#pragma unroll
+        for (int j = 0; j < 4; ++j) s[r] += sumsq4(y[r][j]); }
+    wave_sum_n<R>(s);
+    f32x4 gg[4];
+#pragma unroll
+    for (int j = 0; j < 4; ++j) gg[j] = g1[64 * j];
+#pragma unroll
+    for (int r = 0; r < R; ++r) { const float rs = 1.0f / sqrtf(s[r] * (1.f / D) + EPS); f32x4* yr = (f32x4*)(p.out + O_Y + (size_t)(m0 + r) * D) + lane;
+#pragma unroll
+        for (int j = 0; j < 4; ++j) yr[64 * j] = x[r][j] + y[r][j] * rs * gg[j]; }
 }
 
 constexpr int MA_WL = 10752, MA_YS = 8 * MA_WL;
 template <bool FINAL>
 __device__ __forceinline__ void mixer_a_item(const P& p, LAS unsigned char* lds, int q, int wave, int lane) {
+    asm volatile("" : "+v"(lane));
     const bool smp = q >= 256; const int b = q >> 5, cc = q & 31, sidx = q - 256;
     const int row0 = smp ? MP + sidx * SSEQ : b * SEQ + cc * 64;
     const int c = wave * 64 + lane;
@@ -374,12 +464,7 @@
     LAS float* RB = (LAS float*)(wl + 2560);
     LAS float* IB = (LAS float*)(wl + 2560 + 4096);
     LAS float* YS = (LAS float*)(lds + MA_YS);
-    bf16x8 BR[2][4], BI[2][4];
-    { const bf16x8* wf = (const bf16x8*)(p.ws + WS_WRF) + (size_t)wave * 8 * 64 + lane;
-#pragma unroll
-      for (int ks = 0; ks < 2; ++ks)
-#pragma unroll
-        for (int nt = 0; nt < 4; ++nt) { BR[ks][nt] = wf[(ks * 4 + nt) * 64]; BI[ks][nt] = wf[(size_t)8 * 8 * 64 + (ks * 4 + nt) * 64]; } }
+    const bf16x8* wfrag = (const bf16x8*)(p.ws + WS_WRF) + (size_t)wave * 8 * 64 + lane;
     const float cw0 = p.w_conv_a[c], cw1 = p.w_conv_a[DA + c], cw2 = p.w_conv_a[2 * DA + c], cw3 = p.w_conv_a[3 * DA + c], cb = p.b_conv_a[c];
     const float br = p.b_r[c], bi = p.b_i[c];
     const float m8sp = -8.0f * log1pf(expf(-p.lam[c]));
@@ -387,24 +472,40 @@
     if (smp) { const float* sc = p.st_conv + (size_t)sidx * 3 * DA; xm3 = sc[c]; xm2 = sc[DA + c]; xm1 = sc[2 * DA + c]; h = FINAL ? p.st_h[(size_t)sidx * DA + c] : 0.f; }
     else if (cc == 0) { xm3 = xm2 = xm1 = 0.f; h = 0.f; }
     else { const bf16* zp = Z + (size_t)(row0 - 3) * DIN + DA + c; xm3 = bf2f(zp[0]); xm2 = bf2f(zp[DIN]); xm1 = bf2f(zp[2 * DIN]); h = 0.f;
-        if (FINAL) { const float* ag = AGG + (size_t)(b * 32) * 2 * DA + c; for (int k = 0; k < cc; ++k) h = ag[(size_t)k * 2 * DA] * h + ag[(size_t)k * 2 * DA + DA]; } }
+        if (FINAL) { const float* ag = AGG + (size_t)(b * 32) * 2 * DA + c;
+#pragma unroll 1
+            for (int k0 = 0; k0 < cc; k0 += 16) { float Pk[16], Hk[16];
+#pragma unroll
+                for (int j = 0; j < 16; ++j) { const int kk = (k0 + j < cc) ? k0 + j : 0; Pk[j] = ag[(size_t)kk * 2 * DA]; Hk[j] = ag[(size_t)kk * 2 * DA + DA]; }
+#pragma unroll
+                for (int j = 0; j < 16; ++j) if (k0 + j < cc) h = Pk[j] * h + Hk[j]; } } }
     const bool first = !smp && cc == 0;
     float slog = 0.f;
     bf16* MIX = (bf16*)(p.ws + WS_MIX);
     const f32x4 ga = *(const f32x4*)(p.g_out_a + lane * 8), gb = *(const f32x4*)(p.g_out_a + lane * 8 + 4);
+    unsigned short xr[16], gr[16];
+    { const bf16* zr0 = Z + (size_t)row0 * DIN + c;
+#pragma unroll
+      for (int tt = 0; tt < 16; ++tt) { xr[tt] = zr0[(size_t)tt * DIN + DA]; gr[tt] = FINAL ? zr0[(size_t)tt * DIN] : (unsigned short)0; } }
 #pragma unroll 1
     for (int sc = 0; sc < 4; ++sc) {
         float xc[16];
-        const bf16* zr = Z + (size_t)(row0 + sc * 16) * DIN + c;
-#pragma unroll
-        for (int tt = 0; tt < 16; ++tt) { const float xin = bf2f(zr[(size_t)tt * DIN + DA]);
+#pragma unroll
+        for (int tt = 0; tt < 16; ++tt) { const float xin = bf2f(xr[tt]);
             const float v = cb + cw0 * xm3 + cw1 * xm2 + cw2 * xm1 + cw3 * xin; xm3 = xm2; xm2 = xm1; xm1 = xin; xc[tt] = v; XC[tt * 72 + lane] = (bf16)f2bf(v); }
+        float gt[16];
+#pragma unroll
+        for (int tt = 0; tt < 16; ++tt) gt[tt] = bf2f(gr[tt]);
+        if (sc < 3) { const bf16* zn = Z + (size_t)(row0 + (sc + 1) * 16) * DIN + c;
+#pragma unroll
+            for (int tt = 0; tt < 16; ++tt) { xr[tt] = zn[(size_t)tt * DIN + DA]; if (FINAL) gr[tt] = zn[(size_t)tt * DIN]; } }
         LDS_WAIT();
         const bf16x8 a0 = *(const LAS bf16x8*)(XC + (lane & 15) * 72 + (lane >> 4) * 8), a1 = *(const LAS bf16x8*)(XC + (lane & 15) * 72 + 32 + (lane >> 4) * 8);
 #pragma unroll
         for (int nt = 0; nt < 4; ++nt) { pg8::f32x4 ar = {0.f, 0.f, 0.f, 0.f}, ai = {0.f, 0.f, 0.f, 0.f};
-            ar = __builtin_amdgcn_mfma_f32_16x16x32_bf16(a0, BR[0][nt], ar, 0, 0, 0); ar = __builtin_amdgcn_mfma_f32_16x16x32_bf16(a1, BR[1][nt], ar, 0, 0, 0);
-            ai = __builtin_amdgcn_mfma_f32_16x16x32_bf16(a0, BI[0][nt], ai, 0, 0, 0); ai = __builtin_amdgcn_mfma_f32_16x16x32_bf16(a1, BI[1][nt], ai, 0, 0, 0);
+            const bf16x8 br0 = wfrag[nt * 64], br1 = wfrag[(4 + nt) * 64], bi0 = wfrag[(size_t)8 * 8 * 64 + nt * 64], bi1 = wfrag[(size_t)8 * 8 * 64 + (4 + nt) * 64];
+            ar = __builtin_amdgcn_mfma_f32_16x16x32_bf16(a0, br0, ar, 0, 0, 0); ar = __builtin_amdgcn_mfma_f32_16x16x32_bf16(a1, br1, ar, 0, 0, 0);
+            ai = __builtin_amdgcn_mfma_f32_16x16x32_bf16(a0, bi0, ai, 0, 0, 0); ai = __builtin_amdgcn_mfma_f32_16x16x32_bf16(a1, bi1, ai, 0, 0, 0);
 #pragma unroll
             for (int r = 0; r < 4; ++r) { RB[((lane >> 4) * 4 + r) * 64 + nt * 16 + (lane & 15)] = ar[r]; IB[((lane >> 4) * 4 + r) * 64 + nt * 16 + (lane & 15)] = ai[r]; } }
         LDS_WAIT();
@@ -413,9 +514,11 @@
         for (int tt = 0; tt < 16; ++tt) {
             const float rg = sigmoidf_(RB[tt * 64 + lane] + br), ig = sigmoidf_(IB[tt * 64 + lane] + bi);
             const float la = m8sp * rg; const float a = __builtin_amdgcn_exp2f(1.4426950408889634f * la);
-            float mult = sqrtf(-expm1f(2.0f * la)); if (first && sc == 0 && tt == 0) mult = 1.0f;
+            const float x2 = la + la; const float ser = -x2 * (1.0f + x2 * (0.5f + x2 * (0.16666667f + x2 * (0.041666668f + x2 * 0.0083333338f))));
+            const float om = x2 > -0.25f ? ser : 1.0f - a * a;
+            float mult = __builtin_amdgcn_sqrtf(om); if (first && sc == 0 && tt == 0) mult = 1.0f;
             h = a * h + mult * (ig * xc[tt]); slog += la;
-            if (FINAL) { const float g = bf2f(zr[(size_t)tt * DIN]); YS[tt * DA + c] = h * pg8::gelu_tanh(g); }
+            if (FINAL) YS[tt * DA + c] = h * pg8::gelu_tanh(gt[tt]);
         }
         LDS_WAIT();
         if (FINAL) {
@@ -439,60 +542,86 @@
 }
 
 constexpr int VP = 132;
+constexpr int MB_GOB = 512 * VP * 2;
 __device__ __forceinline__ void mixer_b_item(const P& p, LAS unsigned char* lds, int k, int wave, int lane) {
+    asm volatile("" : "+v"(lane));
     const bool smp = k >= 128; const int sidx = k - 128; const int L = smp ? 64 : 128; const int row0 = smp ? MP + sidx * SSEQ : k * 128;
     const bf16* Z = (const bf16*)(p.ws + WS_Z);
     LAS bf16* VNt = (LAS bf16*)lds;
+    LAS float* GOB = (LAS float*)(lds + MB_GOB);
+    GOB[threadIdx.x] = p.g_out_b[threadIdx.x];
     const int RW = L / 8;
     {
     float gv[8], bv[8];
 #pragma unroll
     for (int e = 0; e < 8; ++e) { gv[e] = p.g_v[e * 64 + lane]; bv[e] = p.b_v[e * 64 + lane]; }
 #pragma unroll 1
-    for (int jj = 0; jj < RW; ++jj) { const int j = wave * RW + jj; const bf16* zr = Z + (size_t)(row0 + j) * DIN + 3 * DA;
-        float v[8]; float s = 0.f;
-#pragma unroll
-        for (int e = 0; e < 8; ++e) { v[e] = bf2f(zr[e * 64 + lane]); s += v[e]; }
-        const float mu = wave_sum(s) * (1.f / DB); float s2 = 0.f;
-#pragma unroll
-        for (int e = 0; e < 8; ++e) { v[e] -= mu; s2 += v[e] * v[e]; }
-        const float rstd = 1.0f / sqrtf(wave_sum(s2) * (1.f / DB) + EPS);
-#pragma unroll
-        for (int e = 0; e < 8; ++e) { const float vn = v[e] * rstd * gv[e] + bv[e]; VNt[(e * 64 + lane) * VP + j] = (bf16)f2bf(vn);
-            if (smp) p.out[O_VS + ((size_t)sidx * SSEQ + j) * DB + e * 64 + lane] = vn; }
+    for (int jj = 0; jj < RW; jj += 4) { const int j0 = wave * RW + jj;
+        float v[4][8]; float s[4];
+#pragma unroll
+        for (int r = 0; r < 4; ++r) { const bf16* zr = Z + (size_t)(row0 + j0 + r) * DIN + 3 * DA;
+#pragma unroll
+            for (int e = 0; e < 8; ++e) v[r][e] = bf2f(zr[e * 64 + lane]); }
+#pragma unroll
+        for (int r = 0; r < 4; ++r) { s[r] = 0.f;
+#pragma unroll
+            for (int e = 0; e < 8; ++e) s[r] += v[r][e]; }
+        wave_sum_n<4>(s);
+        float s2[4];
+#pragma unroll
+        for (int r = 0; r < 4; ++r) { const float mu = s[r] * (1.f / DB); s2[r] = 0.f;
+#pragma unroll
+            for (int e = 0; e < 8; ++e) { v[r][e] -= mu; s2[r] += v[r][e] * v[r][e]; } }
+        wave_sum_n<4>(s2);
+#pragma unroll
+        for (int r = 0; r < 4; ++r) { const float rstd = 1.0f / sqrtf(s2[r] * (1.f / DB) + EPS); const int j = j0 + r;
+#pragma unroll
+            for (int e = 0; e < 8; ++e) { const float vn = v[r][e] * rstd * gv[e] + bv[e]; VNt[(e * 64 + lane) * VP + j] = (bf16)f2bf(vn);
+                if (smp) p.out[O_VS + ((size_t)sidx * SSEQ + j) * DB + e * 64 + lane] = vn; } }
     }
     }
     __syncthreads();
     if (wave * 16 < L) {
         const int i0 = wave * 16, nks = (smp || i0 < 64) ? 2 : 4;
-        const int il = lane & 15, kg = lane >> 4; const int row = row0 + i0 + il;
+        int il = lane & 15, kg = lane >> 4; asm volatile("" : "+v"(il), "+v"(kg));
+        const int row = row0 + i0 + il;
         bf16* MIX = (bf16*)(p.ws + WS_MIX);
+        bf16x8 wf[2][4]; v2u uraw[4][8]; float bsv[4];
+        const bf16x8* wsf = (const bf16x8*)(p.ws + WS_WSF) + (size_t)wave * 4 * 64 + lane;
+#pragma unroll
+        for (int hh = 0; hh < 4; ++hh) { bsv[hh] = p.b_s[hh * 128 + i0 + il];
+#pragma unroll
+            for (int dt = 0; dt < 8; ++dt) uraw[hh][dt] = *(const v2u*)(Z + (size_t)row * DIN + 2 * DA + hh * 128 + dt * 16 + kg * 4);
+        }
+#pragma unroll
+        for (int ks = 0; ks < 4; ++ks) wf[0][ks] = wsf[ks * 64];
         float ss = 0.f, rs = 0.f;
 #pragma unroll 1
         for (int pass = 0; pass < 2; ++pass) {
-#pragma unroll 1
+            bf16* mrow = MIX + (size_t)row * D + DA + kg * 4; unsigned gobo = (unsigned)(MB_GOB + kg * 16);
+            asm volatile("" : "+v"(mrow), "+v"(gobo));
+#pragma unroll
             for (int hh = 0; hh < 4; ++hh) {
-                bf16x8 wf[4];
-#pragma unroll
-                for (int ks = 0; ks < 4; ++ks) { wf[ks] = (bf16x8){0, 0, 0, 0, 0, 0, 0, 0};
-                    if (ks < nks) { const float* wp = p.w_s + ((size_t)hh * 128 + i0 + il) * 128 + ks * 32 + kg * 8; const f32x4 w0 = *(const f32x4*)wp, w1 = *(const f32x4*)(wp + 4);
-                        wf[ks][0] = (short)f2bf(w0.x); wf[ks][1] = (short)f2bf(w0.y); wf[ks][2] = (short)f2bf(w0.z); wf[ks][3] = (short)f2bf(w0.w);
-                        wf[ks][4] = (short)f2bf(w1.x); wf[ks][5] = (short)f2bf(w1.y); wf[ks][6] = (short)f2bf(w1.z); wf[ks][7] = (short)f2bf(w1.w); } }
-                const float bs = p.b_s[hh * 128 + i0 + il];
-#pragma unroll 2
+#pragma unroll
+                for (int ks = 0; ks < 4; ++ks) wf[(hh + 1) & 1][ks] = wsf[(size_t)(((hh + 1) & 3) * 8 * 4 + ks) * 64];
+                unsigned vbase = (unsigned)(((hh * 128 + il) * VP + kg * 8) * 2);
+                asm volatile("" : "+v"(vbase));
+#pragma unroll
                 for (int dt = 0; dt < 8; ++dt) { pg8::f32x4 a = {0.f, 0.f, 0.f, 0.f};
 #pragma unroll
-                    for (int ks = 0; ks < 4; ++ks) if (ks < nks) { const LAS bf16* vp = VNt + (hh * 128 + dt * 16 + il) * VP + ks * 32 + kg * 8;
+                    for (int ks = 0; ks < 4; ++ks) if (ks < nks) { const LAS bf16* vp = (const LAS bf16*)(lds + vbase) + (dt * 16) * VP + ks * 32;
                         typedef short s16x4 __attribute__((ext_vector_type(4)));
                         const s16x4 lo = *(const LAS s16x4*)vp, hi = *(const LAS s16x4*)(vp + 4);
                         const bf16x8 af = {lo[0], lo[1], lo[2], lo[3], hi[0], hi[1], hi[2], hi[3]};
-                        a = __builtin_amdgcn_mfma_f32_16x16x32_bf16(af, wf[ks], a, 0, 0, 0); }
-                    const int d0 = hh * 128 + dt * 16 + kg * 4; const pg8::f32x4 u4 = pg8::bf4_to_f4(Z + (size_t)row * DIN + 2 * DA + d0);
-                    const pg8::f32x4 yv = u4 * (a + bs);
+                        a = __builtin_amdgcn_mfma_f32_16x16x32_bf16(af, wf[hh & 1][ks], a, 0, 0, 0); }
+                    const v2u ur = uraw[hh][dt];
+                    const pg8::f32x4 u4 = {__builtin_bit_cast(float, ur.x << 16), __builtin_bit_cast(float, ur.x & 0xffff0000u), __builtin_bit_cast(float, ur.y << 16), __builtin_bit_cast(float, ur.y & 0xffff0000u)};
+                    const pg8::f32x4 yv = u4 * (a + bsv[hh]);
                     if (pass == 0) ss += (yv[0] * yv[0] + yv[1] * yv[1]) + (yv[2] * yv[2] + yv[3] * yv[3]);
-                    else { const f32x4 g = *(const f32x4*)(p.g_out_b + d0);
+                    else { const f32x4 g = *(const LAS f32x4*)(lds + gobo + (hh * 128 + dt * 16) * 4);
                         v2u o; o.x = pk2(yv[0] * rs * g.x, yv[1] * rs * g.y); o.y = pk2(yv[2] * rs * g.z, yv[3] * rs * g.w);
-                        *(v2u*)(MIX + (size_t)row * D + DA + d0) = o; }
+                        *(v2u*)(mrow + hh * 128 + dt * 16) = o; }
+                    __builtin_amdgcn_sched_barrier(0);
                 }
             }
             if (pass == 0) { ss += __shfl_xor(ss, 16); ss += __shfl_xor(ss, 32); rs = 1.0f / sqrtf(ss * (1.f / DB) + EPS); }
@@ -500,7 +629,6 @@
     }
     __syncthreads();
 }
-
 
 #define XB_TMO      128
 #define XB_XCNT(j)  (256  + 64 * (j))
@@ -602,9 +730,13 @@
 #ifndef MIX_REPS
 #define MIX_REPS 1
 #endif
+#ifndef REP_MASK
+#define REP_MASK 0
+#endif
+#define PHASE(k) for (int r_ = 0; r_ < ((((REP_MASK) >> (k)) & 1) ? 2 : 1); ++r_) if (r_ && (xcd_barrier(bar), false)) {} else if (IN(k))
 #define SEAM(k) do { if (IN(k) && IN((k) + 1)) { for (int r_ = 0; r_ < SYNC_REPS; ++r_) xcd_barrier(bar); } } while (0)
 
-    if (IN(0)) {
+    PHASE(0) {
         LAS float* scr = (LAS float*)(lds + wave * 16384);
         constexpr int I_IN = (D / 64) * (DIN / 32), I_O = (D / 64) * (D / 32), I_UP = (D / 64) * (FF2 / 32), I_DN = (FF / 64) * (D / 32);
         for (int it = gw; it < I_IN + I_O + I_UP + I_DN; it += NGW) { int r = it;
@@ -615,39 +747,47 @@
         for (int idx = bx * 512 + tid; idx < 2 * 8 * 8 * 64 * 8; idx += G * 512) { const int j = idx & 7, ln = (idx >> 3) & 63, f = (idx >> 9) & 7, hh = (idx >> 12) & 7, mat = idx >> 15;
             const int d = (f >> 2) * 32 + (ln >> 4) * 8 + j, e = (f & 3) * 16 + (ln & 15);
             ((bf16*)(ws + WS_WRF))[idx] = (bf16)f2bf((mat ? p.w_i : p.w_r)[(size_t)hh * 4096 + d * 64 + e]); }
-        for (int m = gw; m < M; m += NGW) row_pre1(p, m, lane);
+        for (int idx = bx * 512 + tid; idx < 4 * 8 * 4 * 64 * 8; idx += G * 512) { const int j = idx & 7, ln = (idx >> 3) & 63, ks = (idx >> 9) & 3, it = (idx >> 11) & 7, hh = idx >> 14;
+            ((bf16*)(ws + WS_WSF))[idx] = (bf16)f2bf(p.w_s[((size_t)hh * 128 + it * 16 + (ln & 15)) * 128 + ks * 32 + (ln >> 4) * 8 + j]); }
+        for (int m0 = gw * 2; m0 < M; m0 += NGW * 2) rows_pre1<2>(p, m0, lane);
         __syncthreads();
     }
     SEAM(0);
-    if (IN(1)) { pg8::Gemm g{XN, Wt_in, M, DIN, D}; pg8::StaticOrder S; S.init(M, DIN, G, bx);
-        pg8::EpiBf16<0> E{Zb, DIN, nullptr, 0, 0, 1.f};
-        pg8::gemm_phase<pg8::EpiBf16<0>, pg8::StaticOrder, true, true>(lds, g, S, E); }
+    PHASE(1) { pg8::Gemm g{XN, Wt_in, M, DIN, D, D}; pg8::ComboOrder S; S.init(MP, DIN, D, G, bx, 64, 4, 4);
+        pg8::EpiZ E{Zb, DIN, (float*)(ws + WS_ZP), (size_t)1024 * DIN};
+        pg8::gemm_phase<pg8::EpiZ, pg8::ComboOrder, true, true>(lds, g, S, E); }
     SEAM(1);
     for (int rep_ = 0; rep_ < MIX_REPS; ++rep_) {
-    if (IN(2)) { for (int it = bx; it < NB * 31; it += G) { const int q = (it / 31) * 32 + it % 31; mixer_a_item<false>(p, lds, q, wave, lane); } }
+    PHASE(2) {
+        for (int idx = bx * 512 + tid; idx < 1024 * (DIN / 8); idx += G * 512) {
+            const f32x4* zp = (const f32x4*)(ws + WS_ZP) + (size_t)idx * 2; constexpr size_t SS = (size_t)1024 * DIN / 4;
+            const f32x4 a = (zp[0] + zp[SS]) + (zp[2 * SS] + zp[3 * SS]), b2 = (zp[1] + zp[SS + 1]) + (zp[2 * SS + 1] + zp[3 * SS + 1]);
+            v4u o; o.x = pk2(a.x, a.y); o.y = pk2(a.z, a.w); o.z = pk2(b2.x, b2.y); o.w = pk2(b2.z, b2.w);
+            *((v4u*)(Zb + (size_t)MP * DIN) + idx) = o; }
+        for (int it = bx; it < NB * 31; it += G) { const int q = (it / 31) * 32 + it % 31; mixer_a_item<false>(p, lds, q, wave, lane); } }
     SEAM(2);
-    if (IN(3)) { for (int it = bx; it < 272 + 144; it += G) { if (it < 272) mixer_a_item<true>(p, lds, it, wave, lane); else mixer_b_item(p, lds, it - 272, wave, lane); } }
+    PHASE(3) { for (int it = bx; it < 272 + 144; it += G) { if (it < 272) mixer_a_item<true>(p, lds, it, wave, lane); else mixer_b_item(p, lds, it - 272, wave, lane); } }
     SEAM(3);
     }
-    if (IN(4)) { pg8::Gemm g{MIX, Wt_o, M, D, D}; pg8::StaticOrder S; S.init(M, D, G, bx);
-        pg8::EpiF32 E{p.out + O_Y, D, nullptr};
-        pg8::gemm_phase<pg8::EpiF32, pg8::StaticOrder, true, true>(lds, g, S, E); }
+    PHASE(4) { pg8::Gemm g{MIX, Wt_o, M, D, D, D}; pg8::ComboOrder S; S.init(MP, D, D, G, bx, 64, 4, 4);
+        pg8::EpiF32 E{p.out + O_Y, D, nullptr, 64, (float*)(ws + WS_YP), (size_t)1024 * D};
+        pg8::gemm_phase<pg8::EpiF32, pg8::ComboOrder, true, true>(lds, g, S, E); }
     SEAM(4);
-    if (IN(5)) { for (int m = gw; m < M; m += NGW) row_post1(p, m, lane); }
+    PHASE(5) { for (int m0 = gw * 2; m0 < M; m0 += NGW * 2) rows_post1<2>(p, m0, lane); }
     SEAM(5);
-    if (IN(6)) { pg8::Gemm g{XNB, Wt_up, 512, FF2, D}; pg8::StaticOrder S; S.init(512, FF2, G, bx);
+    PHASE(6) { pg8::Gemm g{XNB, Wt_up, 512, FF2, D, D}; pg8::StaticOrder S; S.init(512, FF2, D, G, bx);
         pg8::EpiBf16<0> E{UB, FF2, nullptr, 0, 0, 1.f};
         pg8::gemm_phase<pg8::EpiBf16<0>, pg8::StaticOrder, true, true>(lds, g, S, E); }
     SEAM(6);
-    if (IN(7)) { pg8::Gemm g{XN, Wt_up, M, FF2, D}; pg8::StaticOrder S; S.init(M, FF2, G, bx);
+    PHASE(7) { pg8::Gemm g{XN, Wt_up, M, FF2, D, D}; pg8::StaticOrder S; S.init(M, FF2, D, G, bx);
         pg8::EpiConvGeglu E{HB, UB, p.st_ffn, p.w_conv_f, p.b_conv_f, p.out + O_FP, p.out + O_FS};
         pg8::gemm_phase<pg8::EpiConvGeglu, pg8::StaticOrder, true, true>(lds, g, S, E); }
     SEAM(7);
-    if (IN(8)) { pg8::Gemm g{HB, Wt_dn, M, D, FF}; pg8::StaticOrder S; S.init(M, D, G, bx);
-        pg8::EpiF32 E{Fb, D, nullptr};
-        pg8::gemm_phase<pg8::EpiF32, pg8::StaticOrder, true, true>(lds, g, S, E); }
+    PHASE(8) { pg8::Gemm g{HB, Wt_dn, M, D, FF, FF}; pg8::ComboOrder S; S.init(MP, D, FF, G, bx, 64, 4, 8);
+        pg8::EpiF32 E{Fb, D, nullptr, 64, (float*)(ws + WS_FP), (size_t)1024 * D};
+        pg8::gemm_phase<pg8::EpiF32, pg8::ComboOrder, true, true>(lds, g, S, E); }
     SEAM(8);
-    if (IN(9)) { for (int m = gw; m < M; m += NGW) row_post2(p, m, lane); }
+    PHASE(9) { for (int m0 = gw * 2; m0 < M; m0 += NGW * 2) rows_post2<2>(p, m0, lane); }
 #undef IN
 #undef SEAM
 }
```

After: 764.4 us. 1.13x faster.
